# Performance work log

Measured on AMD Instinct MI355X. Metric: run time of the kernel, lower is better.

The kernel has to match this reference:

```python
"""Hybrid diffusion / flow-matching backbone: DEPTH interleaved layers over latent tokens with an un-noised context prefix.

Layer i uses token mixer (i mod 2): 0 = multi-head latent attention (low-rank KV, decoupled 2-D axial rotary key),
1 = multi-scale centred pooling mixer (PoolFormer style). Every layer is followed by a PEER product-key expert FFN.
Each sub-layer: h = x*(1+scale)+shift (adaLN from SiLU(c) or SiLU(c_ctx)), x <- LayerNorm(alpha*x + gate*sublayer(h)).

Inputs:  x (BATCH, SEQ, D_MODEL), c (BATCH, D_MODEL), ctx (BATCH, CTX_LEN, D_MODEL), c_ctx (D_MODEL,), plus weights.
Output:  latent stream (BATCH, SEQ, D_MODEL).
"""
import jax, jax.numpy as jnp
from jax import lax

D_MODEL = 1024
BATCH = 2
SEQ = 8192
DEPTH = 4

GRID_W = 64
CTX_LEN = 256
N_MIXERS = 2
N_MLA_LAYERS = (DEPTH + N_MIXERS - 1) // N_MIXERS
N_POOL_LAYERS = DEPTH // N_MIXERS
MLA_HEADS = 8
QK_NOPE_DIM = 128
QK_ROPE_DIM = 64
V_HEAD_DIM = 128
Q_LORA_RANK = 384
KV_LORA_RANK = 256
MLA_IN_DIM = Q_LORA_RANK + KV_LORA_RANK + QK_ROPE_DIM
ROPE_THETA = 10000.0
Q_BLOCK = 128
POOL_WINDOWS = (2, 4, 8, 16)
N_POOL_GROUPS = 4
POOL_GROUP_DIM = D_MODEL // N_POOL_GROUPS
PEER_HEADS = 8
PEER_N_KEYS = 128
PEER_N_EXPERTS = PEER_N_KEYS * PEER_N_KEYS
PEER_QUERY_DIM = 256
PEER_HALF = PEER_QUERY_DIM // 2
PEER_TOPK = 16
PEER_BLOCK = 128
LN_EPS = 1e-5
RMS_EPS = 1e-6
DEEPNORM_ALPHA = (2.0 * DEPTH) ** 0.25
DEEPNORM_BETA = (8.0 * DEPTH) ** -0.25
N_MOD = 6


def _layernorm(x, g, b):
    xf = x.astype(jnp.float32)
    mu = jnp.mean(xf, axis=-1, keepdims=True)
    var = jnp.mean(jnp.square(xf - mu), axis=-1, keepdims=True)
    return ((xf - mu) * lax.rsqrt(var + LN_EPS) * g + b).astype(x.dtype)


def _rmsnorm(x, g):
    xf = x.astype(jnp.float32)
    return (xf * lax.rsqrt(jnp.mean(jnp.square(xf), axis=-1, keepdims=True) + RMS_EPS) * g).astype(x.dtype)


def _axial_rope_tables(n_tokens):
    rows_n = n_tokens // GRID_W
    row = jnp.repeat(jnp.arange(rows_n), GRID_W).astype(jnp.float32)
    col = jnp.tile(jnp.arange(GRID_W), rows_n).astype(jnp.float32)
    n_freq = QK_ROPE_DIM // 4
    freqs = ROPE_THETA ** (-jnp.arange(n_freq, dtype=jnp.float32) / n_freq)
    ang = jnp.concatenate([row[:, None] * freqs, col[:, None] * freqs], axis=-1)
    return jnp.cos(ang), jnp.sin(ang)


def _apply_rope(x, cos, sin):
    half = x.shape[-1] // 2
    xf = x.astype(jnp.float32)
    x1, x2 = xf[..., :half], xf[..., half:]
    return jnp.concatenate([x1 * cos - x2 * sin, x1 * sin + x2 * cos], axis=-1).astype(x.dtype)


def _block_attention(q, k, v):
    b, s, h, dk = q.shape
    scale = dk ** -0.5
    qb = q.reshape(b, s // Q_BLOCK, Q_BLOCK, h, dk).transpose(1, 0, 2, 3, 4)

    def one(qblk):
        sc = jnp.einsum('bqhd,bkhd->bhqk', qblk, k, preferred_element_type=jnp.float32) * scale
        p = jax.nn.softmax(sc, axis=-1).astype(v.dtype)
        return jnp.einsum('bhqk,bkhd->bqhd', p, v)

    o = lax.map(one, qb)
    return o.transpose(1, 0, 2, 3, 4).reshape(b, s, h * v.shape[-1])


def _mla_qkv(h, rope, w_in, q_norm_g, kv_norm_g, w_uq, w_ukv, with_queries):
    b, l, _ = h.shape
    z = h @ w_in
    c_q = z[..., :Q_LORA_RANK]
    c_kv = z[..., Q_LORA_RANK:Q_LORA_RANK + KV_LORA_RANK]
    k_rope = z[..., Q_LORA_RANK + KV_LORA_RANK:]
    kv = (_rmsnorm(c_kv, kv_norm_g) @ w_ukv).reshape(b, l, MLA_HEADS, QK_NOPE_DIM + V_HEAD_DIM)
    k_nope, v = kv[..., :QK_NOPE_DIM], kv[..., QK_NOPE_DIM:]
    if rope is not None:
        cos, sin = rope
        k_rope = _apply_rope(k_rope, cos, sin)
    k = jnp.concatenate([k_nope, jnp.broadcast_to(k_rope[:, :, None, :], (b, l, MLA_HEADS, QK_ROPE_DIM))], axis=-1)
    if not with_queries:
        return None, k, v
    q = (_rmsnorm(c_q, q_norm_g) @ w_uq).reshape(b, l, MLA_HEADS, QK_NOPE_DIM + QK_ROPE_DIM)
    q_nope, q_rope = q[..., :QK_NOPE_DIM], q[..., QK_NOPE_DIM:]
    if rope is not None:
        q_rope = _apply_rope(q_rope, cos[:, None, :], sin[:, None, :])
    return jnp.concatenate([q_nope, q_rope], axis=-1), k, v


def _centred_mean_minus_self(x, window):
    b, l, ch = x.shape
    xf = x.astype(jnp.float32)
    cs = jnp.concatenate([jnp.zeros((b, 1, ch), jnp.float32), jnp.cumsum(xf, axis=1)], axis=1)
    t = jnp.arange(l)
    lo = jnp.clip(t - window // 2, 0, l)
    hi = jnp.clip(t + window // 2, 0, l)
    tot = jnp.take(cs, hi, axis=1) - jnp.take(cs, lo, axis=1)
    cnt = (hi - lo).astype(jnp.float32)[None, :, None]
    return (tot / cnt - xf).astype(x.dtype)


def _pool_mixer(h, w_in, w_grp, scale, w_out):
    b, l, _ = h.shape
    zg = (h @ w_in).reshape(b, l, N_POOL_GROUPS, POOL_GROUP_DIM)
    pooled = jnp.stack([_centred_mean_minus_self(zg[:, :, g], POOL_WINDOWS[g]) for g in range(N_POOL_GROUPS)], axis=2)
    y = jnp.einsum('blgc,gcd->blgd', pooled, w_grp).reshape(b, l, D_MODEL) * scale
    return y @ w_out


def _peer(h, w_q, k1, k2, u_tab, v_tab):
    b, l, d = h.shape
    q = (h @ w_q).reshape(b, l, PEER_HEADS, 2, PEER_HALF)
    s1 = jnp.einsum('blhc,hnc->blhn', q[..., 0, :], k1, preferred_element_type=jnp.float32)
    s2 = jnp.einsum('blhc,hnc->blhn', q[..., 1, :], k2, preferred_element_type=jnp.float32)
    v1, i1 = lax.top_k(s1, PEER_TOPK)
    v2, i2 = lax.top_k(s2, PEER_TOPK)
    cand_s = (v1[..., :, None] + v2[..., None, :]).reshape(b, l, PEER_HEADS, PEER_TOPK * PEER_TOPK)
    cand_i = (i1[..., :, None] * PEER_N_KEYS + i2[..., None, :]).reshape(b, l, PEER_HEADS, PEER_TOPK * PEER_TOPK)
    top_s, pos = lax.top_k(cand_s, PEER_TOPK)
    idx = jnp.take_along_axis(cand_i, pos, axis=-1)
    g = jax.nn.softmax(top_s, axis=-1).astype(h.dtype)
    n_blk = (b * l) // PEER_BLOCK
    n_sel = PEER_HEADS * PEER_TOPK
    hb = h.reshape(n_blk, PEER_BLOCK, d)
    ib = idx.reshape(n_blk, PEER_BLOCK, n_sel)
    gb = g.reshape(n_blk, PEER_BLOCK, n_sel)

    def one(args):
        hx, ix, gx = args
        u = jnp.take(u_tab, ix, axis=0)
        a = jax.nn.gelu(jnp.einsum('ted,td->te', u, hx), approximate=False)
        vv = jnp.take(v_tab, ix, axis=0)
        return jnp.einsum('te,ted->td', gx * a, vv)

    return lax.map(one, (hb, ib, gb)).reshape(b, l, d)


def _post_norm(x, y, gate, g, b):
    return _layernorm(DEEPNORM_ALPHA * x + gate * y, g, b)


def setup_inputs(seed: int = 0) -> dict:
    key = jax.random.key(seed)
    ks = jax.random.split(key, 24)
    nrm = lambda k, shp, s: jax.random.normal(k, shp, jnp.float32) * s
    D = D_MODEL
    return {
        "x": nrm(ks[0], (BATCH, SEQ, D), 1.0),
        "c": nrm(ks[1], (BATCH, D), 1.0),
        "ctx": nrm(ks[2], (BATCH, CTX_LEN, D), 1.0),
        "c_ctx": nrm(ks[3], (D,), 1.0),
        "w_mod": nrm(ks[4], (DEPTH, D, N_MOD * D), 0.5 * D ** -0.5),
        "b_mod": nrm(ks[5], (DEPTH, N_MOD * D), 0.02),
        "ln_g": 1.0 + nrm(ks[6], (DEPTH, 2, D), 0.05),
        "ln_b": nrm(ks[7], (DEPTH, 2, D), 0.02),
        "mla_w_in": nrm(ks[8], (N_MLA_LAYERS, D, MLA_IN_DIM), D ** -0.5),
        "mla_q_norm": 1.0 + nrm(ks[9], (N_MLA_LAYERS, Q_LORA_RANK), 0.05),
        "mla_kv_norm": 1.0 + nrm(ks[10], (N_MLA_LAYERS, KV_LORA_RANK), 0.05),
        "mla_w_uq": nrm(ks[11], (N_MLA_LAYERS, Q_LORA_RANK, MLA_HEADS * (QK_NOPE_DIM + QK_ROPE_DIM)), Q_LORA_RANK ** -0.5),
        "mla_w_ukv": nrm(ks[12], (N_MLA_LAYERS, KV_LORA_RANK, MLA_HEADS * (QK_NOPE_DIM + V_HEAD_DIM)), KV_LORA_RANK ** -0.5),
        "mla_w_o": nrm(ks[13], (N_MLA_LAYERS, MLA_HEADS * V_HEAD_DIM, D), DEEPNORM_BETA * (MLA_HEADS * V_HEAD_DIM) ** -0.5),
        "pool_w_in": nrm(ks[14], (N_POOL_LAYERS, D, D), D ** -0.5),
        "pool_w_grp": nrm(ks[15], (N_POOL_LAYERS, N_POOL_GROUPS, POOL_GROUP_DIM, POOL_GROUP_DIM), POOL_GROUP_DIM ** -0.5),
        "pool_scale": 1.0 + nrm(ks[16], (N_POOL_LAYERS, D), 0.1),
        "pool_w_out": nrm(ks[17], (N_POOL_LAYERS, D, D), DEEPNORM_BETA * D ** -0.5),
        "peer_w_q": nrm(ks[18], (DEPTH, D, PEER_HEADS * PEER_QUERY_DIM), D ** -0.5),
        "peer_k1": nrm(ks[19], (DEPTH, PEER_HEADS, PEER_N_KEYS, PEER_HALF), PEER_HALF ** -0.5),
        "peer_k2": nrm(ks[20], (DEPTH, PEER_HEADS, PEER_N_KEYS, PEER_HALF), PEER_HALF ** -0.5),
        "peer_u": nrm(ks[21], (DEPTH, PEER_N_EXPERTS, D), D ** -0.5),
        "peer_v": nrm(ks[22], (DEPTH, PEER_N_EXPERTS, D), DEEPNORM_BETA),
    }


def reference(x, c, ctx, c_ctx, w_mod, b_mod, ln_g, ln_b, mla_w_in, mla_q_norm, mla_kv_norm, mla_w_uq, mla_w_ukv, mla_w_o,
              pool_w_in, pool_w_grp, pool_scale, pool_w_out, peer_w_q, peer_k1, peer_k2, peer_u, peer_v):
    b, s, _ = x.shape
    rope = _axial_rope_tables(s)
    silu_c = jax.nn.silu(c)
    silu_ctx = jax.nn.silu(c_ctx)
    for i in range(DEPTH):
        mixer = i % N_MIXERS
        j = i // N_MIXERS
        ctx_needed = any(k % N_MIXERS == 0 for k in range(i + 1, DEPTH))
        ml = (silu_c @ w_mod[i] + b_mod[i])[:, None, :]
        mc = silu_ctx @ w_mod[i] + b_mod[i]
        sh1, sc1, g1, sh2, sc2, g2 = jnp.split(ml, N_MOD, axis=-1)
        csh1, csc1, cg1, csh2, csc2, cg2 = jnp.split(mc, N_MOD, axis=-1)
        hx = x * (1.0 + sc1) + sh1
        hc = ctx * (1.0 + csc1) + csh1
        if mixer == 0:
            w = (mla_w_in[j], mla_q_norm[j], mla_kv_norm[j], mla_w_uq[j], mla_w_ukv[j])
            q, k, v = _mla_qkv(hx, rope, *w, True)
            qc, kc, vc = _mla_qkv(hc, None, *w, ctx_needed)
            y = _block_attention(q, jnp.concatenate([k, kc], axis=1), jnp.concatenate([v, vc], axis=1)) @ mla_w_o[j]
            if ctx_needed:
                yc = _block_attention(qc, kc, vc) @ mla_w_o[j]
        else:
            w = (pool_w_in[j], pool_w_grp[j], pool_scale[j], pool_w_out[j])
            y = _pool_mixer(hx, *w)
            if ctx_needed:
                yc = _pool_mixer(hc, *w)
        pw = (peer_w_q[i], peer_k1[i], peer_k2[i], peer_u[i], peer_v[i])
        x = _post_norm(x, y, g1, ln_g[i, 0], ln_b[i, 0])
        x = _post_norm(x, _peer(x * (1.0 + sc2) + sh2, *pw), g2, ln_g[i, 1], ln_b[i, 1])
        if ctx_needed:
            ctx = _post_norm(ctx, yc, cg1, ln_g[i, 0], ln_b[i, 0])
            ctx = _post_norm(ctx, _peer(ctx * (1.0 + csc2) + csh2, *pw), cg2, ln_g[i, 1], ln_b[i, 1])
    return x
```

## Files before the change

### kernel.hip

```cpp
#include <hip/hip_runtime.h>
#include <hip/hip_cooperative_groups.h>
#include <cstdio>
#include <cstdint>
#include <cstring>
namespace cg = cooperative_groups;

#ifndef MK_ONE_LAUNCH
#define MK_ONE_LAUNCH 1
#endif

#ifndef PROBE_PH
#define PROBE_PH -1
#endif
#ifndef PROBE_N
#define PROBE_N 0
#endif
#ifndef PROBE_MODE
#define PROBE_MODE 0
#endif
#define DEV __device__ __forceinline__
#define PHASE __device__ __forceinline__
typedef _Float16 hf;
typedef _Float16 h2v __attribute__((ext_vector_type(2)));
typedef _Float16 h4v __attribute__((ext_vector_type(4)));
typedef _Float16 h8v __attribute__((ext_vector_type(8)));
typedef short s4v __attribute__((ext_vector_type(4)));
typedef float f4v __attribute__((ext_vector_type(4)));
typedef float f16v __attribute__((ext_vector_type(16)));
typedef unsigned u4v __attribute__((ext_vector_type(4)));
typedef int i4v __attribute__((ext_vector_type(4)));
typedef float f2v __attribute__((ext_vector_type(2)));

constexpr int DM = 1024, NB = 2, SEQ = 8192, DEPTH = 4, CTXL = 256;
constexpr int NTOK = NB * SEQ;
constexpr int NCTX = NB * CTXL;
constexpr int MALL = NTOK + NCTX;
constexpr int TKV = SEQ + CTXL;
constexpr int NH = 8, DK = 192, DV = 128;
constexpr int NEXP = 16384;
constexpr float ALPHA = 1.681792830507429f;
constexpr float LN_EPS = 1e-5f, RMS_EPS = 1e-6f;
constexpr int NTHR = 512;

constexpr size_t al256(size_t x) { return (x + 255) & ~(size_t)255; }
constexpr size_t OFF_BAR = 0;
constexpr size_t OFF_MOD = 16384;
constexpr size_t OFF_ROPE = OFF_MOD + al256((size_t)4 * 3 * 6144 * 4);
constexpr size_t OFF_X = OFF_ROPE + (size_t)2 * 8192 * 32 * 4;
constexpr size_t SZ_A32 = (size_t)MALL * 1024 * 4, SZ_A16 = (size_t)MALL * 1024 * 2;
constexpr size_t OFF_H = OFF_X + SZ_A32;
constexpr size_t OFF_Z = OFF_H + SZ_A16;
constexpr size_t OFF_ATT = OFF_Z + SZ_A16;
constexpr size_t OFF_Y = OFF_ATT + SZ_A16;
constexpr size_t OFF_PQ = OFF_Y + SZ_A16;
constexpr size_t OFF_Q = OFF_PQ + 2 * SZ_A16;
constexpr size_t OFF_QC = OFF_Q + (size_t)NB * NH * SEQ * DK * 2;
constexpr size_t OFF_K = OFF_QC + (size_t)NB * NH * CTXL * DK * 2;
constexpr size_t OFF_KR = OFF_K + (size_t)NB * NH * TKV * 128 * 2;
constexpr size_t OFF_V = OFF_KR + (size_t)NB * TKV * 64 * 2;
constexpr size_t OFF_IDX = OFF_V + (size_t)NB * NH * TKV * DV * 2;
constexpr size_t OFF_G = OFF_IDX + (size_t)MALL * 128 * 4;
constexpr size_t OFF_WIN = OFF_G + (size_t)MALL * 128 * 4;
constexpr size_t OFF_WUQ = OFF_WIN + (size_t)2 * 768 * 1024 * 2;
constexpr size_t OFF_WUKV = OFF_WUQ + (size_t)2 * 1536 * 384 * 2;
constexpr size_t OFF_WO = OFF_WUKV + (size_t)2 * 2048 * 256 * 2;
constexpr size_t OFF_PWIN = OFF_WO + (size_t)2 * 1024 * 1024 * 2;
constexpr size_t OFF_PGRP = OFF_PWIN + (size_t)2 * 1024 * 1024 * 2;
constexpr size_t OFF_PWOUT = OFF_PGRP + (size_t)2 * 1024 * 256 * 2;
constexpr size_t OFF_PEERWQ = OFF_PWOUT + (size_t)2 * 1024 * 1024 * 2;
constexpr size_t OFF_K1 = OFF_PEERWQ + (size_t)4 * 2048 * 1024 * 2;
constexpr size_t OFF_K2 = OFF_K1 + (size_t)4 * 8 * 128 * 128 * 2;
constexpr size_t OFF_U8 = OFF_K2 + (size_t)4 * 8 * 128 * 128 * 2;
constexpr size_t OFF_V8 = OFF_U8 + (size_t)4 * NEXP * 1024;
constexpr size_t OFF_SU = OFF_V8 + (size_t)4 * NEXP * 1024;
constexpr size_t OFF_SV = OFF_SU + (size_t)4 * NEXP * 4;
constexpr size_t OFF_PD = OFF_SV + (size_t)4 * NEXP * 4;
constexpr size_t OFF_W = OFF_PD + (size_t)8 * MALL * 128 * 4;
constexpr size_t OFF_RSSP = OFF_W + (size_t)MALL * 128 * 4;
constexpr size_t WS_END = OFF_RSSP + (size_t)MALL * 8 * 4;

struct TJob { const float* src; hf* dst; const float* gs; int K, N, Npad, tile0; };
constexpr int NJOBS = 28;
struct Params {
  const float* in[23];
  float* out;
  char* ws;
  TJob jobs[NJOBS];
  int njobs, ntiles, pad0, pad1;
};
typedef const __attribute__((address_space(4))) Params* PP;
enum { I_X = 0, I_C, I_CTX, I_CCTX, I_WMOD, I_BMOD, I_LNG, I_LNB, I_MWIN, I_MQN, I_MKVN, I_MWUQ, I_MWUKV, I_MWO, I_PWIN, I_PGRP, I_PSCALE, I_PWOUT, I_EWQ, I_EK1, I_EK2, I_EU, I_EV };

DEV int get_tid() { int t = __builtin_amdgcn_workitem_id_x(); asm volatile("" : "+v"(t)); return t; }
DEV int crow(int r, int hi) { return (r & 3) + 8 * (r >> 2) + 4 * hi; }
DEV float wave_sum(float v) {
#pragma unroll
  for (int o = 32; o > 0; o >>= 1) v += __shfl_xor(v, o);
  return v;
}
DEV float dot8(h8v a, h8v b, float c) {
  const h2v* pa = (const h2v*)&a; const h2v* pb = (const h2v*)&b;
#pragma unroll
  for (int i = 0; i < 4; ++i) c = __builtin_amdgcn_fdot2(pa[i], pb[i], c, false);
  return c;
}
DEV float silu(float x) { return x / (1.f + __expf(-x)); }

constexpr int G_BM = 256, G_BN = 128, G_BK = 64;
constexpr int LDS_A_BYTES = G_BM * G_BK * 2, LDS_B_BYTES = G_BN * G_BK * 2;
constexpr int G_STAGES = 3;
constexpr int LDS_RS_OFF = G_STAGES * (LDS_A_BYTES + LDS_B_BYTES);
constexpr int NQL = 6;
constexpr int LDS_ATT = 2 * 16384 + 2 * 24576 + 2048 + 8 * NQL * 1024, LDS_GEMM = LDS_RS_OFF + 2048;
constexpr int LDS_TOTAL = LDS_ATT > LDS_GEMM ? LDS_ATT : LDS_GEMM;
DEV int swz(int row, int ch) { return row * 128 + ((ch ^ ((row >> 1) & 7)) << 4); }


DEV h4v pack4(float a, float b, float c, float d) { h4v t; t[0] = (hf)a; t[1] = (hf)b; t[2] = (hf)c; t[3] = (hf)d; return t; }
struct EpiStore {
  hf* out; int ldo; const float* cscale;
  DEV void operator()(const f16v (&acc)[2][2], int m0, int n0, int wr, int wc, int r32, int hi, float*, char* stage) const {
    const int cb = n0 + wc * 64 + 4 * hi, lane = r32 + 32 * hi;
    f4v cs[2][4];
#pragma unroll
    for (int ni = 0; ni < 2; ++ni)
#pragma unroll
      for (int g = 0; g < 4; ++g) { cs[ni][g] = (f4v){1.f, 1.f, 1.f, 1.f}; if (cscale) cs[ni][g] = *(const f4v*)(cscale + cb + ni * 32 + g * 8); }
#pragma unroll
    for (int mi = 0; mi < 2; ++mi) {
#pragma unroll
      for (int ni = 0; ni < 2; ++ni)
#pragma unroll
        for (int g = 0; g < 4; ++g)
          *(h4v*)(stage + r32 * 144 + (ni * 32 + g * 8 + 4 * hi) * 2) = pack4(acc[ni][mi][4 * g] * cs[ni][g][0], acc[ni][mi][4 * g + 1] * cs[ni][g][1], acc[ni][mi][4 * g + 2] * cs[ni][g][2], acc[ni][mi][4 * g + 3] * cs[ni][g][3]);
      asm volatile("s_waitcnt lgkmcnt(0)" ::: "memory");
      hf* dst = out + (size_t)(m0 + wr * 64 + mi * 32 + (lane >> 3)) * ldo + n0 + wc * 64 + (lane & 7) * 8;
#pragma unroll
      for (int i = 0; i < 4; ++i) { const h8v v = *(const h8v*)(stage + (i * 8 + (lane >> 3)) * 144 + (lane & 7) * 16); *(h8v*)(dst + (size_t)(i * 8) * ldo) = v; }
      asm volatile("s_waitcnt lgkmcnt(0)" ::: "memory");
    }
  }
};
struct EpiZ {
  hf* Z; hf* KR; const float* cosT; const float* sinT; float* RSSP;
  DEV void operator()(const f16v (&acc)[2][2], int m0, int n0, int wr, int wc, int r32, int hi, float* rsl, char*) const {
    const int cb = n0 + wc * 64 + 4 * hi;
#pragma unroll
    for (int mi = 0; mi < 2; ++mi) { float q = 0.f;
#pragma unroll
      for (int ni = 0; ni < 2; ++ni)
#pragma unroll
        for (int r = 0; r < 16; ++r) q = fmaf(acc[ni][mi][r], acc[ni][mi][r], q);
      { auto rr = __builtin_amdgcn_permlane32_swap(__float_as_uint(q), __float_as_uint(q), false, false); q = __uint_as_float(rr[0]) + __uint_as_float(rr[1]); }
      if (hi == 0) rsl[wc * 256 + wr * 64 + mi * 32 + r32] = q; }
    __syncthreads();
    { const int t = get_tid(); if (t < 256) RSSP[(size_t)(m0 + t) * 8 + (n0 >> 7)] = rsl[t] + rsl[256 + t]; }
#pragma unroll
    for (int mi = 0; mi < 2; ++mi) {
      const int row = m0 + wr * 64 + mi * 32 + r32;
      hf* dst = Z + (size_t)row * 768 + cb;
#pragma unroll
      for (int ni = 0; ni < 2; ++ni)
#pragma unroll
        for (int g = 0; g < 4; ++g) *(h4v*)(dst + ni * 32 + g * 8) = pack4(acc[ni][mi][4 * g], acc[ni][mi][4 * g + 1], acc[ni][mi][4 * g + 2], acc[ni][mi][4 * g + 3]);
      if (n0 + wc * 64 == 640) {
        int bt; const bool rope = row < NTOK; const int s = row & 8191;
        if (rope) bt = (row >> 13) * TKV + s; else { const int rr = row - NTOK; bt = (rr >> 8) * TKV + SEQ + (rr & 255); }
        hf* d = KR + (size_t)bt * 64 + 4 * hi;
#pragma unroll
        for (int g = 0; g < 4; ++g) {
          f4v c = {1.f, 1.f, 1.f, 1.f}, sn = {0.f, 0.f, 0.f, 0.f};
          if (rope) { c = *(const f4v*)(cosT + s * 32 + g * 8 + 4 * hi); sn = *(const f4v*)(sinT + s * 32 + g * 8 + 4 * hi); }
          float o1[4], o2[4];
#pragma unroll
          for (int i = 0; i < 4; ++i) { const float x1 = acc[0][mi][4 * g + i], x2 = acc[1][mi][4 * g + i]; o1[i] = x1 * c[i] - x2 * sn[i]; o2[i] = x1 * sn[i] + x2 * c[i]; }
          *(h4v*)(d + g * 8) = pack4(o1[0], o1[1], o1[2], o1[3]); *(h4v*)(d + 32 + g * 8) = pack4(o2[0], o2[1], o2[2], o2[3]);
        }
      }
    }
  }
};
struct EpiQ {
  hf* Q; hf* Qc; const float* cosT; const float* sinT; const float* RSSP;
  DEV void operator()(const f16v (&acc)[2][2], int m0, int n0, int wr, int wc, int r32, int hi, float*, char*) const {
    const int cc = (n0 + wc * 64) >> 6, head = cc / 3, part = cc - head * 3;
#pragma unroll
    for (int mi = 0; mi < 2; ++mi) {
      const int lr = wr * 64 + mi * 32 + r32, row = m0 + lr; const float* pp = RSSP + (size_t)row * 8; const float sc = rsqrtf((pp[0] + pp[1] + pp[2]) * (1.f / 384.f) + RMS_EPS);
      hf* dst; const bool rope = (part == 2) && (row < NTOK); const int s = row & 8191;
      if (row < NTOK) dst = Q + ((size_t)((row >> 13) * NH + head) * SEQ + s) * DK;
      else { const int rr = row - NTOK; dst = Qc + ((size_t)((rr >> 8) * NH + head) * CTXL + (rr & 255)) * DK; }
      dst += part * 64 + 4 * hi;
#pragma unroll
      for (int g = 0; g < 4; ++g) {
        f4v c = {1.f, 1.f, 1.f, 1.f}, sn = {0.f, 0.f, 0.f, 0.f};
        if (rope) { c = *(const f4v*)(cosT + s * 32 + g * 8 + 4 * hi); sn = *(const f4v*)(sinT + s * 32 + g * 8 + 4 * hi); }
        float o1[4], o2[4];
#pragma unroll
        for (int i = 0; i < 4; ++i) { const float x1 = acc[0][mi][4 * g + i] * sc, x2 = acc[1][mi][4 * g + i] * sc; o1[i] = x1 * c[i] - x2 * sn[i]; o2[i] = x1 * sn[i] + x2 * c[i]; }
        *(h4v*)(dst + g * 8) = pack4(o1[0], o1[1], o1[2], o1[3]); *(h4v*)(dst + 32 + g * 8) = pack4(o2[0], o2[1], o2[2], o2[3]);
      }
    }
  }
};
struct EpiKV {
  hf* Kb; long voff; const float* RSSP;
  DEV void operator()(const f16v (&acc)[2][2], int m0, int n0, int wr, int wc, int r32, int hi, float*, char*) const {
    const int cc = (n0 + wc * 64) >> 6, head = cc >> 2, part = cc & 3;
    hf* basep = Kb + (part >= 2 ? voff : 0l) + (part & 1) * 64 + 4 * hi;
#pragma unroll
    for (int mi = 0; mi < 2; ++mi) {
      const int lr = wr * 64 + mi * 32 + r32, row = m0 + lr; const float* pp = RSSP + (size_t)row * 8; const float sc = rsqrtf((pp[3] + pp[4]) * (1.f / 256.f) + RMS_EPS);
      int b, t;
      if (row < NTOK) { b = row >> 13; t = row & 8191; } else { const int rr = row - NTOK; b = rr >> 8; t = SEQ + (rr & 255); }
      hf* d = basep + ((size_t)(b * NH + head) * TKV + t) * 128;
#pragma unroll
      for (int ni = 0; ni < 2; ++ni)
#pragma unroll
        for (int g = 0; g < 4; ++g) *(h4v*)(d + ni * 32 + g * 8) = pack4(acc[ni][mi][4 * g] * sc, acc[ni][mi][4 * g + 1] * sc, acc[ni][mi][4 * g + 2] * sc, acc[ni][mi][4 * g + 3] * sc);
    }
  }
};

DEV void glds16(const hf* src, char* lds_dst) { __builtin_amdgcn_global_load_lds((const unsigned*)src, (unsigned __attribute__((address_space(3)))*)lds_dst, 16, 0, 0); }
template <class Epi>
PHASE void gemm_phase(const hf* A, int lda, const hf* Bt, int ldb, int M, int N, int K, int group_k, const Epi& epi, char* lds, int bid, int nblk, bool dry) {
  const int ntn = N / G_BN, ntm = M / G_BM, x = bid & 7, nx8 = nblk >> 3;
  const int myM = (ntm - x + 7) >> 3, nitems = myM * ntn;
  if (bid >= nx8 * 8) return;
  const int tid = get_tid(), wid = tid >> 6, lane = tid & 63, r32 = lane & 31, hi = lane >> 5;
  const int wr = wid >> 1, wc = wid & 1;
  char* As = lds; char* Bs = lds + G_STAGES * LDS_A_BYTES;
  char* adst = As + (wid * 32) * 128; char* bdst = Bs + (wid * 16) * 128;
  char* stage = wid < 7 ? As + 2 * LDS_A_BYTES + wid * 4608 : Bs + 2 * LDS_B_BYTES;
  const int nk = K / G_BK;
  const hf* ag[4]; const hf* bg[2];
#define G_PTRS(m0_, n0_) do { const hf* Ap_ = A + (group_k ? ((n0_) / group_k) * group_k : 0);                                                             \
    _Pragma("unroll") for (int j = 0; j < 4; ++j) { const int r = wid * 32 + j * 8 + (lane >> 3), c = (lane & 7) ^ ((r >> 1) & 7); ag[j] = Ap_ + (size_t)((m0_) + r) * lda + c * 8; } \
    _Pragma("unroll") for (int j = 0; j < 2; ++j) { const int r = wid * 16 + j * 8 + (lane >> 3), c = (lane & 7) ^ ((r >> 1) & 7); bg[j] = Bt + (size_t)((n0_) + r) * ldb + c * 8; } } while (0)
#define G_ISSUE(buf, ko) do { if (dry && PROBE_MODE == 2) break; _Pragma("unroll") for (int j = 0; j < 4; ++j) glds16(ag[j] + (ko), adst + (buf) * LDS_A_BYTES + j * 1024); \
    _Pragma("unroll") for (int j = 0; j < 2; ++j) glds16(bg[j] + (ko), bdst + (buf) * LDS_B_BYTES + j * 1024); } while (0)
  int li = bid >> 3;
  if (li >= nitems) return;
  int m0, n0;
  { const int q = li / ntn, nt = li - q * ntn; m0 = (x + 8 * q) * G_BM; n0 = nt * G_BN; }
  G_PTRS(m0, n0); G_ISSUE(0, 0); if (nk > 1) G_ISSUE(1, G_BK);
  for (;;) {
    f16v acc[2][2];
#pragma unroll
    for (int i = 0; i < 2; ++i)
#pragma unroll
      for (int j = 0; j < 2; ++j)
#pragma unroll
        for (int r = 0; r < 16; ++r) acc[i][j][r] = 0.f;
    int cur = 0;
    for (int kt = 0; kt < nk; ++kt) {
      if (kt + 1 < nk) asm volatile("s_waitcnt vmcnt(6) lgkmcnt(0)" ::: "memory"); else asm volatile("s_waitcnt vmcnt(0) lgkmcnt(0)" ::: "memory");
      __builtin_amdgcn_s_barrier();
      asm volatile("" ::: "memory");
      if (kt + 2 < nk) { const int nb = cur == 0 ? 2 : cur - 1; G_ISSUE(nb, (kt + 2) * G_BK); }
      const char* Ab = As + cur * LDS_A_BYTES; const char* Bb = Bs + cur * LDS_B_BYTES;
      if (!(dry && PROBE_MODE == 3))
#pragma unroll
      for (int ks = 0; ks < 4; ++ks) {
        const int ch = ks * 2 + hi;
        const h8v a0 = *(const h8v*)(Ab + swz(wr * 64 + r32, ch)), a1 = *(const h8v*)(Ab + swz(wr * 64 + 32 + r32, ch));
        const h8v b0 = *(const h8v*)(Bb + swz(wc * 64 + r32, ch)), b1 = *(const h8v*)(Bb + swz(wc * 64 + 32 + r32, ch));
        acc[0][0] = __builtin_amdgcn_mfma_f32_32x32x16_f16(b0, a0, acc[0][0], 0, 0, 0);
        acc[0][1] = __builtin_amdgcn_mfma_f32_32x32x16_f16(b0, a1, acc[0][1], 0, 0, 0);
        acc[1][0] = __builtin_amdgcn_mfma_f32_32x32x16_f16(b1, a0, acc[1][0], 0, 0, 0);
        acc[1][1] = __builtin_amdgcn_mfma_f32_32x32x16_f16(b1, a1, acc[1][1], 0, 0, 0);
      }
      cur = cur == 2 ? 0 : cur + 1;
    }
    asm volatile("s_waitcnt lgkmcnt(0)" ::: "memory");
    __syncthreads();
    const int cm0 = m0, cn0 = n0;
    li += nx8;
    const bool more = li < nitems;
    if (more) { const int q = li / ntn, nt = li - q * ntn; m0 = (x + 8 * q) * G_BM; n0 = nt * G_BN; G_PTRS(m0, n0); G_ISSUE(0, 0); if (nk > 1) G_ISSUE(1, G_BK); }
    if (dry && PROBE_MODE == 1) { float sink = 0.f;
#pragma unroll
      for (int i = 0; i < 2; ++i)
#pragma unroll
        for (int j = 0; j < 2; ++j)
#pragma unroll
          for (int r = 0; r < 16; ++r) sink += acc[i][j][r];
      if (sink == 1.2345e-30f) *(float*)(lds + LDS_RS_OFF) = sink; }
    else epi(acc, cm0, cn0, wr, wc, r32, hi, (float*)(lds + LDS_RS_OFF), stage);
    if (!more) break;
  }
#undef G_PTRS
#undef G_ISSUE
  __syncthreads();
}

constexpr int SHM_V = 64 * DV * 2, SHM_K = 64 * DK * 2;
#define KSWZ(row, colB) ((row) * 384 + ((colB) ^ (((row) & 7) << 4)))
#define SBAR() __builtin_amdgcn_sched_barrier(0)
constexpr float ATT_SCALE = 0.07216878364870322f;
constexpr float ATT_THR = 8.f;

DEV unsigned cvtpk(float lo, float hi) { h2v t; t.x = (hf)lo; t.y = (hf)hi; return *(unsigned*)&t; }

DEV void partialSM(f16v& p0, f16v& p1, float& m_reg, float& mn, float& alpha) {
  constexpr float C = ATT_SCALE * 1.4426950408889634f;
  float pmax = p0[0];
#pragma unroll
  for (int r = 1; r < 16; ++r) pmax = fmaxf(pmax, p0[r]);
#pragma unroll
  for (int r = 0; r < 16; ++r) pmax = fmaxf(pmax, p1[r]);
  { auto rr = __builtin_amdgcn_permlane32_swap(__float_as_uint(pmax), __float_as_uint(pmax), false, false);
    pmax = fmaxf(__uint_as_float(rr[0]), __uint_as_float(rr[1])); }
  if (__builtin_expect(__all(pmax - m_reg <= ATT_THR / ATT_SCALE), 1)) { mn = m_reg; alpha = 1.f; }
  else { mn = fmaxf(m_reg, pmax); alpha = __builtin_amdgcn_exp2f((m_reg - mn) * C); m_reg = mn; }
  const float mnC = -mn * C;
#pragma unroll
  for (int r = 0; r < 16; ++r) p0[r] = fmaf(p0[r], C, mnC);
#pragma unroll
  for (int r = 0; r < 16; ++r) p1[r] = fmaf(p1[r], C, mnC);
#pragma unroll
  for (int r = 0; r < 16; ++r) p0[r] = __builtin_amdgcn_exp2f(p0[r]);
}
DEV void finishSM(f16v& p0, f16v& p1, float alpha, float& l_reg, h8v& pa0, h8v& pa1, h8v& pa2, h8v& pa3) {
#pragma unroll
  for (int r = 0; r < 16; ++r) p1[r] = __builtin_amdgcn_exp2f(p1[r]);
  float ps = 0.f;
#pragma unroll
  for (int r = 0; r < 16; ++r) ps += p0[r];
#pragma unroll
  for (int r = 0; r < 16; ++r) ps += p1[r];
  { auto rr = __builtin_amdgcn_permlane32_swap(__float_as_uint(ps), __float_as_uint(ps), false, false);
    ps = __uint_as_float(rr[0]) + __uint_as_float(rr[1]); }
  l_reg = l_reg * alpha + ps;
#define PK4(P, BASE, OUT) do { unsigned a0 = cvtpk(P[BASE + 0], P[BASE + 1]), a1 = cvtpk(P[BASE + 2], P[BASE + 3]);   \
    unsigned b0 = cvtpk(P[BASE + 4], P[BASE + 5]), b1 = cvtpk(P[BASE + 6], P[BASE + 7]);                              \
    auto r0 = __builtin_amdgcn_permlane32_swap(a0, b0, false, false); auto r1 = __builtin_amdgcn_permlane32_swap(a1, b1, false, false); \
    u4v w = {r0[0], r1[0], r0[1], r1[1]}; OUT = *reinterpret_cast<h8v*>(&w); } while (0)
  PK4(p0, 0, pa0); PK4(p0, 8, pa1); PK4(p1, 0, pa2); PK4(p1, 8, pa3);
#undef PK4
}
DEV void qkt(f16v& p0, f16v& p1, const char* Ks, const h8v* qr, const char* qrl, int r32, int hi) {
#pragma unroll
  for (int r = 0; r < 16; ++r) { p0[r] = 0.f; p1[r] = 0.f; }
#pragma unroll
  for (int d0 = 0; d0 < 12; ++d0) {
    const int cb = (d0 * 16 + hi * 8) * 2;
    const h8v b0 = *reinterpret_cast<const h8v*>(Ks + KSWZ(r32, cb));
    const h8v b1 = *reinterpret_cast<const h8v*>(Ks + KSWZ(32 + r32, cb));
    const h8v q = d0 < 12 - NQL ? qr[d0 < 12 - NQL ? d0 : 0] : *reinterpret_cast<const h8v*>(qrl + (d0 - (12 - NQL)) * 1024);
    p0 = __builtin_amdgcn_mfma_f32_32x32x16_f16(b0, q, p0, 0, 0, 0);
    p1 = __builtin_amdgcn_mfma_f32_32x32x16_f16(b1, q, p1, 0, 0, 0);
  }
}
DEV int v_st(int k, int c) { const int kk = (k & ~0xC) | ((k & 4) << 1) | ((k & 8) >> 1); return ((kk >> 3) * 4 + (c >> 5)) * 512 + ((kk & 7) * 32 + (c & 31)) * 2; }
DEV int v_rd_base(int lane) { return ((lane & 3) << 3) | (((lane >> 2) & 3) << 6) | (((lane >> 4) & 1) << 5) | (((lane >> 5) & 1) << 8); }
constexpr int v_rd_off(int d0, int ks, int half) { return d0 * 512 + ks * 4096 + half * 2048; }
template <int OFF> DEV s4v tr_read(int vb) {
  s4v r; asm volatile("ds_read_b64_tr_b16 %0, %1 offset:%2" : "=&v"(r) : "v"(vb), "i"(OFF) : "memory"); return r;
}
template <int D0> DEV void pv_one(f16v& od, int vb, h8v pa0, h8v pa1, h8v pa2, h8v pa3) {
  const s4v l0 = tr_read<v_rd_off(D0, 0, 0)>(vb), h0 = tr_read<v_rd_off(D0, 0, 1)>(vb), l1 = tr_read<v_rd_off(D0, 1, 0)>(vb), h1 = tr_read<v_rd_off(D0, 1, 1)>(vb);
  const s4v l2 = tr_read<v_rd_off(D0, 2, 0)>(vb), h2 = tr_read<v_rd_off(D0, 2, 1)>(vb), l3 = tr_read<v_rd_off(D0, 3, 0)>(vb), h3 = tr_read<v_rd_off(D0, 3, 1)>(vb);
  asm volatile("s_waitcnt lgkmcnt(0)" ::: "memory"); SBAR();
#define PKV(L, H) ({ s4v l_ = (L), h_ = (H); short __attribute__((ext_vector_type(8))) t_ = {l_[0], l_[1], l_[2], l_[3], h_[0], h_[1], h_[2], h_[3]}; *reinterpret_cast<h8v*>(&t_); })
  od = __builtin_amdgcn_mfma_f32_32x32x16_f16(pa0, PKV(l0, h0), od, 0, 0, 0);
  od = __builtin_amdgcn_mfma_f32_32x32x16_f16(pa1, PKV(l1, h1), od, 0, 0, 0);
  od = __builtin_amdgcn_mfma_f32_32x32x16_f16(pa2, PKV(l2, h2), od, 0, 0, 0);
  od = __builtin_amdgcn_mfma_f32_32x32x16_f16(pa3, PKV(l3, h3), od, 0, 0, 0);
#undef PKV
}
DEV void pv_d0(f16v* o, int vb, h8v pa0, h8v pa1, h8v pa2, h8v pa3) {
  pv_one<0>(o[0], vb, pa0, pa1, pa2, pa3); pv_one<1>(o[1], vb, pa0, pa1, pa2, pa3); pv_one<2>(o[2], vb, pa0, pa1, pa2, pa3); pv_one<3>(o[3], vb, pa0, pa1, pa2, pa3);
}

DEV void attn_body(const hf* __restrict__ Qb, const hf* __restrict__ Kh, const hf* __restrict__ Rh, const hf* __restrict__ Vh, hf* __restrict__ Ob, int seq, char* lds) {
  const int tid = get_tid(), wid = tid >> 6, lane = tid & 63, r32 = lane & 31, hi = lane >> 5;
  char* V_lds = lds; char* K_lds = lds + 2 * SHM_V;
  float* wsm = (float*)(lds + 2 * SHM_V + 2 * SHM_K) + wid * 64; float* li_l = wsm; float* al_l = wsm + 32;
  float m_reg = -1e30f, l_reg = 0.f; f16v o[4]; h8v qr[12 - NQL];
  char* qrl = lds + 2 * SHM_V + 2 * SHM_K + 2048 + wid * (NQL * 1024) + lane * 16;
#pragma unroll
  for (int d = 0; d < 4; ++d)
#pragma unroll
    for (int r = 0; r < 16; ++r) o[d][r] = 0.f;
  const hf* Qw = Qb + (size_t)(wid * 32 + r32) * DK + hi * 8;
#pragma unroll
  for (int d0 = 0; d0 < 12 - NQL; ++d0) qr[d0] = *(const h8v*)(Qw + d0 * 16);
#pragma unroll
  for (int d0 = 12 - NQL; d0 < 12; ++d0) *(h8v*)(qrl + (d0 - (12 - NQL)) * 1024) = *(const h8v*)(Qw + d0 * 16);
  const int sr = tid >> 4, sc = (tid & 15) * 8, vst0 = v_st(sr, sc), vst1 = v_st(32 + sr, sc);
  const int krow = tid >> 3, kch = tid & 7, kst = KSWZ(krow, kch * 16);
  const int vb0 = (int)(uintptr_t)V_lds + v_rd_base(lane);
  const hf* Vg = Vh + (size_t)sr * DV + sc; const hf* Kg = Kh + (size_t)krow * 128 + kch * 8; const hf* Rg = Rh + (size_t)krow * 64 + kch * 8;
  h8v vs0, vs1, ks0, ks1, ks2;
#define SLOAD(k0) do { vs0 = *(const h8v*)(Vg + (size_t)(k0) * DV); vs1 = *(const h8v*)(Vg + (size_t)((k0) + 32) * DV); \
    ks0 = *(const h8v*)(Kg + (size_t)(k0) * 128); ks1 = *(const h8v*)(Kg + (size_t)(k0) * 128 + 64); ks2 = *(const h8v*)(Rg + (size_t)(k0) * 64); } while (0)
#define SWRITE(b) do { *(h8v*)(V_lds + (b) * SHM_V + vst0) = vs0; *(h8v*)(V_lds + (b) * SHM_V + vst1) = vs1;          \
    *(h8v*)(K_lds + (b) * SHM_K + kst) = ks0; *(h8v*)(K_lds + (b) * SHM_K + kst + 128) = ks1; *(h8v*)(K_lds + (b) * SHM_K + kst + 256) = ks2; } while (0)
#define RESC(a) do { if (__any((a) < 1.f)) { if (hi == 0) al_l[r32] = (a); asm volatile("s_waitcnt lgkmcnt(0)" ::: "memory"); \
    _Pragma("unroll") for (int d = 0; d < 4; ++d) _Pragma("unroll") for (int r = 0; r < 16; ++r) o[d][r] *= al_l[crow(r, hi)]; } } while (0)
  f16v pA0, pA1, pB0, pB1; float mnA, mnB, alA, alB; h8v pa0, pa1, pa2, pa3; const int NT = seq / 64;
  SLOAD(0); SWRITE(0); __syncthreads();
  qkt(pA0, pA1, K_lds, qr, qrl, r32, hi); partialSM(pA0, pA1, m_reg, mnA, alA);
  SLOAD(64);
  SWRITE(1); __syncthreads();
  for (int j = 1; j + 1 < NT; j += 2) {
    SBAR(); qkt(pB0, pB1, K_lds + SHM_K, qr, qrl, r32, hi);
    finishSM(pA0, pA1, alA, l_reg, pa0, pa1, pa2, pa3); SBAR();
    SLOAD((j + 1) * 64); SBAR();
    pv_d0(o, vb0, pa0, pa1, pa2, pa3); partialSM(pB0, pB1, m_reg, mnB, alB);
    __syncthreads(); SWRITE(0);
    RESC(alB); __syncthreads();
    SBAR(); qkt(pA0, pA1, K_lds, qr, qrl, r32, hi);
    finishSM(pB0, pB1, alB, l_reg, pa0, pa1, pa2, pa3); SBAR();
    SLOAD((j + 2) * 64); SBAR();
    pv_d0(o, vb0 + SHM_V, pa0, pa1, pa2, pa3); partialSM(pA0, pA1, m_reg, mnA, alA);
    __syncthreads(); SWRITE(1);
    RESC(alA); __syncthreads();
  }
  SBAR(); qkt(pB0, pB1, K_lds + SHM_K, qr, qrl, r32, hi);
  finishSM(pA0, pA1, alA, l_reg, pa0, pa1, pa2, pa3); SBAR();
  pv_d0(o, vb0, pa0, pa1, pa2, pa3); partialSM(pB0, pB1, m_reg, mnB, alB);
  __syncthreads(); RESC(alB);
  finishSM(pB0, pB1, alB, l_reg, pa0, pa1, pa2, pa3); SBAR();
  pv_d0(o, vb0 + SHM_V, pa0, pa1, pa2, pa3);
  if (hi == 0) li_l[r32] = l_reg; asm volatile("s_waitcnt lgkmcnt(0)" ::: "memory");
  float rli[16];
#pragma unroll
  for (int r = 0; r < 16; ++r) rli[r] = __builtin_amdgcn_rcpf(li_l[crow(r, hi)]);
  hf* Ow = Ob + (size_t)(wid * 32) * 1024;
#pragma unroll
  for (int r = 0; r < 16; ++r) { const int orow = crow(r, hi);
#pragma unroll
    for (int d0 = 0; d0 < 4; ++d0) Ow[(size_t)orow * 1024 + d0 * 32 + r32] = (hf)(o[d0][r] * rli[r]); }
  __syncthreads();
#undef SLOAD
#undef SWRITE
#undef RESC
}

PHASE void attn_phase(PP p, bool with_ctx, char* lds, int bid, int nblk) {
  const hf* Q = (const hf*)(p->ws + OFF_Q); const hf* Qc = (const hf*)(p->ws + OFF_QC);
  const hf* Kb = (const hf*)(p->ws + OFF_K); const hf* KR = (const hf*)(p->ws + OFF_KR); const hf* Vb = (const hf*)(p->ws + OFF_V); hf* O = (hf*)(p->ws + OFF_ATT);
  const int nx = NB * NH * (SEQ / 256), nitems = nx + (with_ctx ? NB * NH : 0);
  for (int it = bid; it < nitems; it += nblk) {
    const bool isx = it < nx;
    const int rnd = it >> 8, w = it & 255;
    const int bh = isx ? (w & 7) + 8 * rnd : it - nx, qb = isx ? (w >> 3) : 0;
    const int b = bh >> 3, h = bh & 7, koff = isx ? 0 : SEQ, seq = isx ? TKV : CTXL;
    const hf* Qp = isx ? Q + ((size_t)bh * SEQ + qb * 256) * DK : Qc + (size_t)bh * CTXL * DK;
    const size_t orow = isx ? (size_t)(b * SEQ + qb * 256) : (size_t)(NTOK + b * CTXL);
    attn_body(Qp, Kb + ((size_t)bh * TKV + koff) * 128, KR + ((size_t)b * TKV + koff) * 64, Vb + ((size_t)bh * TKV + koff) * DV, O + orow * 1024 + h * DV, seq, lds);
  }
}

DEV void ln_row(float (&v)[16], int lane, const float* lg, const float* lb, float* xo, hf* ho, const float* sc, const float* sh) {
  float s = 0.f;
#pragma unroll
  for (int i = 0; i < 16; ++i) s += v[i];
  const float mean = wave_sum(s) * (1.f / 1024.f);
  float q = 0.f;
#pragma unroll
  for (int i = 0; i < 16; ++i) { const float d = v[i] - mean; q += d * d; }
  const float rstd = rsqrtf(wave_sum(q) * (1.f / 1024.f) + LN_EPS);
#pragma unroll
  for (int hh = 0; hh < 2; ++hh) {
    const int c0 = hh * 512 + lane * 8;
    float xn[8];
#pragma unroll
    for (int i = 0; i < 8; ++i) xn[i] = (v[hh * 8 + i] - mean) * rstd * lg[c0 + i] + lb[c0 + i];
    if (xo) { *(f4v*)(xo + c0) = (f4v){xn[0], xn[1], xn[2], xn[3]}; *(f4v*)(xo + c0 + 4) = (f4v){xn[4], xn[5], xn[6], xn[7]}; }
    if (ho) { h8v t;
#pragma unroll
      for (int i = 0; i < 8; ++i) t[i] = (hf)(xn[i] * (1.f + sc[c0 + i]) + sh[c0 + i]);
      *(h8v*)(ho + c0) = t; }
  }
}
DEV const float* modp(PP p, int layer, int row, int chunk) { const int mi = row < NTOK ? (row >> 13) : 2; return (const float*)(p->ws + OFF_MOD) + ((size_t)(layer * 3 + mi) * 6 + chunk) * 1024; }

PHASE void ln_phase(PP p, int layer, int which, int M, int bid, int nblk, bool dry) {
  const int wid = get_tid() >> 6, lane = get_tid() & 63;
  float* X = (float*)(p->ws + OFF_X); const hf* Y = (const hf*)(p->ws + OFF_Y); hf* H = (hf*)(p->ws + OFF_H);
  const float* lg = p->in[I_LNG] + (size_t)(layer * 2 + which) * 1024; const float* lb = p->in[I_LNB] + (size_t)(layer * 2 + which) * 1024;
  const bool last = which == 1 && layer == DEPTH - 1;
  for (int row = bid * 8 + wid; row < M; row += nblk * 8) {
    const float* gate = modp(p, layer, row, which ? 5 : 2);
    const float* shn = which ? modp(p, last ? layer : layer + 1, row, 0) : modp(p, layer, row, 3);
    const float* scn = which ? modp(p, last ? layer : layer + 1, row, 1) : modp(p, layer, row, 4);
    float v[16];
#pragma unroll
    for (int hh = 0; hh < 2; ++hh) {
      const int c0 = hh * 512 + lane * 8;
      const f4v x0 = *(const f4v*)(X + (size_t)row * 1024 + c0), x1 = *(const f4v*)(X + (size_t)row * 1024 + c0 + 4);
      const h8v y = *(const h8v*)(Y + (size_t)row * 1024 + c0);
#pragma unroll
      for (int i = 0; i < 4; ++i) { v[hh * 8 + i] = ALPHA * x0[i] + gate[c0 + i] * (float)y[i]; v[hh * 8 + 4 + i] = ALPHA * x1[i] + gate[c0 + 4 + i] * (float)y[4 + i]; }
    }
    float* xo = dry ? (float*)nullptr : (last ? p->out + (size_t)row * 1024 : X + (size_t)row * 1024);
    hf* ho = (dry || last) ? (hf*)nullptr : H + (size_t)row * 1024;
    ln_row(v, lane, lg, lb, xo, ho, scn, shn);
  }
}

PHASE void pool_phase(PP p, int M, int bid, int nblk) {
  const hf* Z = (const hf*)(p->ws + OFF_Z); hf* P = (hf*)(p->ws + OFF_ATT);
  const long total = (long)M * 128;
  for (long idx = (long)bid * NTHR + get_tid(); idx < total; idx += (long)nblk * NTHR) {
    const int row = (int)(idx >> 7), ch = (int)(idx & 127), g = ch >> 5, half = 1 << g;
    int base, L, t;
    if (row < NTOK) { base = row & ~8191; L = SEQ; t = row & 8191; } else { const int rr = row - NTOK; base = NTOK + (rr & ~255); L = CTXL; t = rr & 255; }
    const int lo = max(t - half, 0), hi = min(t + half, L);
    float s[8] = {0, 0, 0, 0, 0, 0, 0, 0};
    for (int u = lo; u < hi; ++u) { const h8v z = *(const h8v*)(Z + (size_t)(base + u) * 1024 + ch * 8);
#pragma unroll
      for (int i = 0; i < 8; ++i) s[i] += (float)z[i]; }
    const h8v zs = *(const h8v*)(Z + (size_t)row * 1024 + ch * 8); const float inv = 1.f / (float)(hi - lo);
    h8v o;
#pragma unroll
    for (int i = 0; i < 8; ++i) o[i] = (hf)(s[i] * inv - (float)zs[i]);
    *(h8v*)(P + (size_t)row * 1024 + ch * 8) = o;
  }
}

DEV unsigned pack_key(float f, unsigned id, unsigned mask) { const unsigned u = __float_as_uint(f); const unsigned m = u ^ ((u & 0x80000000u) ? 0xFFFFFFFFu : 0x80000000u); return (m & ~mask) | id; }
DEV float unpack_val(unsigned key, unsigned mask) { const unsigned m = key & ~mask; const unsigned u = (m & 0x80000000u) ? (m ^ 0x80000000u) : ~m; return __uint_as_float(u); }
DEV void cas(unsigned& a, unsigned& b) { const unsigned mx = a > b ? a : b, mn = a > b ? b : a; a = mx; b = mn; }
template <int N> DEV void bitonic_sort_desc(unsigned (&k)[N]) {
#pragma unroll
  for (int size = 2; size <= N; size <<= 1)
#pragma unroll
    for (int stride = size >> 1; stride > 0; stride >>= 1)
#pragma unroll
      for (int i = 0; i < N; ++i) { const int j = i ^ stride; if (j > i) { if ((i & size) == 0) cas(k[i], k[j]); else cas(k[j], k[i]); } }
}
DEV void bitonic_merge16(unsigned (&k)[16]) {
#pragma unroll
  for (int stride = 8; stride > 0; stride >>= 1)
#pragma unroll
    for (int i = 0; i < 16; ++i) { const int j = i ^ stride; if (j > i) cas(k[i], k[j]); }
}
DEV void merge_top16(unsigned (&a)[16], const unsigned (&b)[16]) {
#pragma unroll
  for (int i = 0; i < 16; ++i) { const unsigned y = b[15 - i]; a[i] = a[i] > y ? a[i] : y; }
  bitonic_merge16(a);
}
DEV void local_top16(const f16v (&acc)[4], int hi, unsigned (&outk)[16]) {
  unsigned g[16], t[16];
#pragma unroll
  for (int mt = 0; mt < 4; ++mt) {
#pragma unroll
    for (int r = 0; r < 16; ++r) t[r] = pack_key(acc[mt][r], (unsigned)(mt * 32 + (r & 3) + 8 * (r >> 2) + 4 * hi), 0x7Fu);
    bitonic_sort_desc<16>(t);
    if (mt == 0) {
#pragma unroll
      for (int r = 0; r < 16; ++r) g[r] = t[r];
    } else merge_top16(g, t);
  }
#pragma unroll
  for (int r = 0; r < 16; ++r) outk[r] = g[r];
}

PHASE void topk_phase(PP p, int layer, int M, char* lds, int bid, int nblk) {
  const int tid = get_tid(), wid = tid >> 6, lane = tid & 63, r32 = lane & 31, hi = lane >> 5;
  const hf* PQ = (const hf*)(p->ws + OFF_PQ);
  int* IDX = (int*)(p->ws + OFF_IDX); float* G = (float*)(p->ws + OFF_G);
  const int h = bid & 7, nper = nblk >> 3;
  char* Klds = lds;
  unsigned char* lut = (unsigned char*)lds + 65536 + wid * 2048 + lane * 32;
  if (bid < nper * 8) {
#pragma unroll
    for (int half = 0; half < 2; ++half) {
      const hf* Kg = (const hf*)(p->ws + (half ? OFF_K2 : OFF_K1)) + ((size_t)(layer * NH + h) * 128) * 128;
#pragma unroll
      for (int q = 0; q < 4; ++q) { const int cidx = tid + q * NTHR, row = cidx >> 4, ch = cidx & 15;
        *(h8v*)(Klds + half * 32768 + row * 256 + ((ch ^ (row & 15)) << 4)) = *(const h8v*)(Kg + (size_t)row * 128 + ch * 8); }
    }
  }
  __syncthreads();
  for (int mt256 = bid >> 3; mt256 < M / 256 && bid < nper * 8; mt256 += nper) {
    const int token = mt256 * 256 + wid * 32 + r32;
    unsigned A1[16], A2[16];
#pragma unroll
    for (int half = 0; half < 2; ++half) {
      f16v acc[4];
#pragma unroll
      for (int m = 0; m < 4; ++m)
#pragma unroll
        for (int r = 0; r < 16; ++r) acc[m][r] = 0.f;
      const hf* qp = PQ + (size_t)token * 2048 + h * 256 + half * 128 + hi * 8;
      h8v bq[8];
#pragma unroll
      for (int ks = 0; ks < 8; ++ks) bq[ks] = *(const h8v*)(qp + ks * 16);
#pragma unroll
      for (int ks = 0; ks < 8; ++ks) {
#pragma unroll
        for (int m = 0; m < 4; ++m) {
          const int row = m * 32 + r32;
          const h8v ak = *(const h8v*)(Klds + half * 32768 + row * 256 + (((ks * 2 + hi) ^ (row & 15)) << 4));
          acc[m] = __builtin_amdgcn_mfma_f32_32x32x16_f16(ak, bq[ks], acc[m], 0, 0, 0);
        }
      }
      if (half == 0) local_top16(acc, hi, A1); else local_top16(acc, hi, A2);
    }
    unsigned L[16];
    {
      unsigned Bq[16];
#pragma unroll
      for (int i = 0; i < 16; ++i) { auto rr = __builtin_amdgcn_permlane32_swap(A1[i], A2[i], false, false); L[i] = rr[0]; Bq[i] = rr[1]; }
      merge_top16(L, Bq);
    }
    float f1[16], f2[16];
    {
      unsigned pk1 = 0, pk2 = 0, w1[4], w2[4];
#pragma unroll
      for (int i = 0; i < 16; ++i) {
        auto rr = __builtin_amdgcn_permlane32_swap(L[i], L[i], false, false);
        const unsigned k1 = rr[0], k2 = rr[1];
        f1[i] = unpack_val(k1, 0x7Fu); f2[i] = unpack_val(k2, 0x7Fu);
        pk1 |= (k1 & 0x7Fu) << (8 * (i & 3)); pk2 |= (k2 & 0x7Fu) << (8 * (i & 3));
        if ((i & 3) == 3) { w1[i >> 2] = pk1; w2[i >> 2] = pk2; pk1 = 0; pk2 = 0; }
      }
      *(u4v*)(lut) = (u4v){w1[0], w1[1], w1[2], w1[3]}; *(u4v*)(lut + 16) = (u4v){w2[0], w2[1], w2[2], w2[3]};
    }
    unsigned c[64];
    {
      int n = 0;
#pragma unroll
      for (int a = 0; a < 16; ++a)
#pragma unroll
        for (int b = 0; b < 16; ++b) if ((a + 1) * (b + 1) <= 16) { c[n] = pack_key(f1[a] + f2[b], (unsigned)(a * 16 + b), 0xFFu); ++n; }
#pragma unroll
      for (int i = 50; i < 64; ++i) c[i] = 0u;
    }
    unsigned T[16];
    {
      unsigned t[16];
#pragma unroll
      for (int grp = 0; grp < 4; ++grp) {
#pragma unroll
        for (int r = 0; r < 16; ++r) t[r] = c[grp * 16 + r];
        bitonic_sort_desc<16>(t);
        if (grp == 0) {
#pragma unroll
          for (int r = 0; r < 16; ++r) T[r] = t[r];
        } else merge_top16(T, t);
      }
    }
    float sv[16]; const float mx = unpack_val(T[0], 0xFFu); float den = 0.f;
#pragma unroll
    for (int i = 0; i < 16; ++i) { sv[i] = __expf(unpack_val(T[i], 0xFFu) - mx); den += sv[i]; }
    const float rden = 1.f / den;
    asm volatile("s_waitcnt lgkmcnt(0)" ::: "memory");
    if (hi == 0) {
      int* ip = IDX + (size_t)token * 128 + h * 16; float* gp = G + (size_t)token * 128 + h * 16;
#pragma unroll
      for (int i = 0; i < 16; ++i) {
        const unsigned id = T[i] & 0xFFu; const int a = id >> 4, b = id & 15;
        const int i1 = lut[a], i2 = lut[16 + b];
        ip[i] = i1 * 128 + i2; gp[i] = sv[i] * rden;
      }
    }
  }
}

DEV float gelu_exact(float x) { return 0.5f * x * (1.f + erff(x * 0.7071067811865476f)); }

struct XRole { int lx, nlx, rank, cnt; };
constexpr int CTL_WORDS = 8;
#define LAS3 __attribute__((address_space(3)))
DEV XRole get_role(PP p, char* lds, int bid, int nblk, bool one_launch) {
  XRole r;
  if (!one_launch) { r.lx = bid & 7; r.nlx = 8; r.rank = bid >> 3; r.cnt = (nblk + 7 - (bid & 7)) >> 3; return r; }
  volatile LAS3 unsigned* st = (volatile LAS3 unsigned*)(lds + LDS_TOTAL);
  if (__builtin_amdgcn_workitem_id_x() == 0 && st[7] == 0u) {
    unsigned* bar = (unsigned*)(p->ws + OFF_BAR); const unsigned x = st[3];
    unsigned lx = 0, nlx = 0, cnt = 1;
    for (unsigned j = 0; j < 16; ++j) { const unsigned c = __hip_atomic_load(&bar[256 + 64 * j], __ATOMIC_RELAXED, __HIP_MEMORY_SCOPE_AGENT); if (c > 0u) { if (j < x) ++lx; ++nlx; } if (j == x) cnt = c > 0u ? c : 1u; }
    st[4] = lx; st[5] = nlx > 0u ? nlx : 1u; st[6] = cnt; st[7] = 1u;
  }
  __syncthreads();
  r.lx = (int)st[4]; r.nlx = (int)st[5]; r.cnt = (int)st[6]; r.rank = (int)st[2];
  return r;
}
DEV void fp8x16_to_f32(u4v d, float (&o)[16]) {
#pragma unroll
  for (int q = 0; q < 4; ++q) { const f2v lo = __builtin_amdgcn_cvt_pk_f32_fp8((int)d[q], false), hi = __builtin_amdgcn_cvt_pk_f32_fp8((int)d[q], true); o[4 * q] = lo[0]; o[4 * q + 1] = lo[1]; o[4 * q + 2] = hi[0]; o[4 * q + 3] = hi[1]; }
}
template <int CTRL> DEV float dpp_mov(float v) { return __builtin_bit_cast(float, __builtin_amdgcn_update_dpp(0, __builtin_bit_cast(int, v), CTRL, 0xF, 0xF, true)); }
PHASE void peer_u_phase(PP p, int layer, int M, const XRole r, int bid, int nblk) {
  const int tid = get_tid(), wid = tid >> 6, lane = tid & 63, g = lane >> 3, c = lane & 7;
  const hf* H = (const hf*)(p->ws + OFF_H); const int* IDX = (const int*)(p->ws + OFF_IDX);
  const int t0 = r.rank * 8 + wid, step = r.cnt * 8;
  const int slot_out = g * 16 + ((c & 4) ? 8 : 0) + ((c & 1) ? 4 : 0) + ((c & 2) ? 2 : 0);
  for (int s = r.lx; s < 8; s += r.nlx) {
    const __amdgpu_buffer_rsrc_t rs = __builtin_amdgcn_make_buffer_rsrc((void*)(p->ws + OFF_U8 + ((size_t)(layer * 8 + s) * NEXP) * 128), 0, NEXP * 128, 0x00020000);
    float* PDs = (float*)(p->ws + OFF_PD) + (size_t)s * MALL * 128 + slot_out;
    const hf* Hs = H + s * 128 + c * 16;
    int eA[16]; u4v dA[16], dB[16]; h8v hA0, hA1, hB0, hB1;
#define U_LOADE(E, tok) do { const i4v* ip_ = (const i4v*)(IDX + (size_t)(tok) * 128 + g * 16); _Pragma("unroll") for (int q = 0; q < 4; ++q) { const i4v t_ = ip_[q]; E[4 * q] = t_[0]; E[4 * q + 1] = t_[1]; E[4 * q + 2] = t_[2]; E[4 * q + 3] = t_[3]; } } while (0)
#define U_ISSUE(D, E, H0, H1, tok) do { _Pragma("unroll") for (int i = 0; i < 16; ++i) D[i] = __builtin_amdgcn_raw_buffer_load_b128(rs, E[i] * 128 + c * 16, 0, 0); \
    H0 = *(const h8v*)(Hs + (size_t)(tok) * 1024); H1 = *(const h8v*)(Hs + (size_t)(tok) * 1024 + 8); } while (0)
#define U_COMPUTE(D, H0, H1, tok) do { const h2v* hp0_ = (const h2v*)&H0; const h2v* hp1_ = (const h2v*)&H1; float pd[16];                        \
    _Pragma("unroll") for (int i = 0; i < 16; ++i) { float a = 0.f;                                                                                  \
      _Pragma("unroll") for (int q = 0; q < 4; ++q) { const int dw = (int)D[i][q];                                                                   \
        a = __builtin_amdgcn_fdot2(__builtin_amdgcn_cvt_scalef32_pk_f16_fp8(dw, 1.0f, false), q < 2 ? hp0_[2 * q] : hp1_[2 * q - 4], a, false);     \
        a = __builtin_amdgcn_fdot2(__builtin_amdgcn_cvt_scalef32_pk_f16_fp8(dw, 1.0f, true), q < 2 ? hp0_[2 * q + 1] : hp1_[2 * q - 3], a, false); } \
      pd[i] = a; }                                                                                                                                    \
    float r8[8], r4[4], r2[2];                                                                                                                        \
    _Pragma("unroll") for (int k = 0; k < 8; ++k) { const float keep = (c & 4) ? pd[8 + k] : pd[k], send = (c & 4) ? pd[k] : pd[8 + k]; r8[k] = keep + dpp_mov<0x141>(send); } \
    _Pragma("unroll") for (int k = 0; k < 4; ++k) { const float keep = (c & 1) ? r8[4 + k] : r8[k], send = (c & 1) ? r8[k] : r8[4 + k]; r4[k] = keep + dpp_mov<0xB1>(send); }  \
    _Pragma("unroll") for (int k = 0; k < 2; ++k) { const float keep = (c & 2) ? r4[2 + k] : r4[k], send = (c & 2) ? r4[k] : r4[2 + k]; r2[k] = keep + dpp_mov<0x4E>(send); }  \
    *(f2v*)(PDs + (size_t)(tok) * 128) = (f2v){r2[0], r2[1]}; } while (0)
    if (t0 < M) { U_LOADE(eA, t0); U_ISSUE(dA, eA, hA0, hA1, t0); }
    if (t0 + step < M) U_LOADE(eA, t0 + step);
    for (int token = t0; token < M; token += 2 * step) {
      if (token + step < M) U_ISSUE(dB, eA, hB0, hB1, token + step);
      if (token + 2 * step < M) U_LOADE(eA, token + 2 * step);
      U_COMPUTE(dA, hA0, hA1, token);
      if (token + step >= M) break;
      if (token + 2 * step < M) U_ISSUE(dA, eA, hA0, hA1, token + 2 * step);
      if (token + 3 * step < M) U_LOADE(eA, token + 3 * step);
      U_COMPUTE(dB, hB0, hB1, token + step);
    }
#undef U_LOADE
#undef U_ISSUE
#undef U_COMPUTE
  }
}
PHASE void peer_w_phase(PP p, int layer, int M, int bid, int nblk) {
  const float* PD = (const float*)(p->ws + OFF_PD); const int* IDX = (const int*)(p->ws + OFF_IDX); const float* G = (const float*)(p->ws + OFF_G);
  const float* SU = (const float*)(p->ws + OFF_SU) + (size_t)layer * NEXP; const float* SV = (const float*)(p->ws + OFF_SV) + (size_t)layer * NEXP;
  float* W = (float*)(p->ws + OFF_W);
  const long total = (long)M * 128;
  for (long i = (long)bid * NTHR + get_tid(); i < total; i += (long)nblk * NTHR) {
    float s = 0.f;
#pragma unroll
    for (int k = 0; k < 8; ++k) s += PD[(size_t)k * MALL * 128 + i];
    const int e = IDX[i];
    W[i] = G[i] * gelu_exact(SU[e] * s) * SV[e];
  }
}
PHASE void peer_v_phase(PP p, int layer, int M, const XRole r, int bid, int nblk) {
  const int tid = get_tid(), wid = tid >> 6, lane = tid & 63, g = lane >> 3, c = lane & 7;
  const int* IDX = (const int*)(p->ws + OFF_IDX); const float* W = (const float*)(p->ws + OFF_W);
  const int t0 = r.rank * 8 + wid, step = r.cnt * 8;
  for (int s = r.lx; s < 8; s += r.nlx) {
    const __amdgpu_buffer_rsrc_t rs = __builtin_amdgcn_make_buffer_rsrc((void*)(p->ws + OFF_V8 + ((size_t)(layer * 8 + s) * NEXP) * 128), 0, NEXP * 128, 0x00020000);
    hf* OUTs = (hf*)(p->ws + OFF_Y) + s * 128 + c * 16 + 2 * g;
    int eA[16]; u4v dA[16], dB[16]; float wA[16], wB[16];
#define V_LOADE(E, tok) do { const i4v* ip_ = (const i4v*)(IDX + (size_t)(tok) * 128 + g * 16); _Pragma("unroll") for (int q = 0; q < 4; ++q) { const i4v t_ = ip_[q]; E[4 * q] = t_[0]; E[4 * q + 1] = t_[1]; E[4 * q + 2] = t_[2]; E[4 * q + 3] = t_[3]; } } while (0)
#define V_ISSUE(D, E, WW, tok) do { _Pragma("unroll") for (int i = 0; i < 16; ++i) D[i] = __builtin_amdgcn_raw_buffer_load_b128(rs, E[i] * 128 + c * 16, 0, 0); \
    const f4v* wp_ = (const f4v*)(W + (size_t)(tok) * 128 + g * 16); _Pragma("unroll") for (int q = 0; q < 4; ++q) { const f4v u_ = wp_[q]; WW[4 * q] = u_[0]; WW[4 * q + 1] = u_[1]; WW[4 * q + 2] = u_[2]; WW[4 * q + 3] = u_[3]; } } while (0)
#define V_COMPUTE(D, WW, tok) do { float acc[16];                                                                                                   \
    _Pragma("unroll") for (int j = 0; j < 16; ++j) acc[j] = 0.f;                                                                                     \
    _Pragma("unroll") for (int i = 0; i < 16; ++i) { float vf[16]; fp8x16_to_f32(D[i], vf);                                                          \
      _Pragma("unroll") for (int j = 0; j < 16; ++j) acc[j] = fmaf(WW[i], vf[j], acc[j]); }                                                          \
    float r8[8], r4[4], r2[2];                                                                                                                        \
    _Pragma("unroll") for (int k = 0; k < 8; ++k) { auto rr = __builtin_amdgcn_permlane32_swap(__float_as_uint(acc[k]), __float_as_uint(acc[8 + k]), false, false); r8[k] = __uint_as_float(rr[0]) + __uint_as_float(rr[1]); } \
    _Pragma("unroll") for (int k = 0; k < 4; ++k) { auto rr = __builtin_amdgcn_permlane16_swap(__float_as_uint(r8[k]), __float_as_uint(r8[4 + k]), false, false); r4[k] = __uint_as_float(rr[0]) + __uint_as_float(rr[1]); }   \
    _Pragma("unroll") for (int k = 0; k < 2; ++k) { const float keep = (g & 1) ? r4[2 + k] : r4[k], send = (g & 1) ? r4[k] : r4[2 + k]; r2[k] = keep + dpp_mov<0x128>(send); }                                                    \
    h2v o_; o_[0] = (hf)r2[0]; o_[1] = (hf)r2[1]; *(h2v*)(OUTs + (size_t)(tok) * 1024) = o_; } while (0)
    if (t0 < M) { V_LOADE(eA, t0); V_ISSUE(dA, eA, wA, t0); }
    if (t0 + step < M) V_LOADE(eA, t0 + step);
    for (int token = t0; token < M; token += 2 * step) {
      if (token + step < M) V_ISSUE(dB, eA, wB, token + step);
      if (token + 2 * step < M) V_LOADE(eA, token + 2 * step);
      V_COMPUTE(dA, wA, token);
      if (token + step >= M) break;
      if (token + 2 * step < M) V_ISSUE(dA, eA, wA, token + 2 * step);
      if (token + 3 * step < M) V_LOADE(eA, token + 3 * step);
      V_COMPUTE(dB, wB, token + step);
    }
#undef V_LOADE
#undef V_ISSUE
#undef V_COMPUTE
  }
}

DEV void transpose_tile(const TJob j, int tile, char* lds) {
  float* T = (float*)lds;
  const int tid = get_tid();
  const int ntn = j.Npad / 64, kt = tile / ntn, nt = tile - kt * ntn, k0 = kt * 64, n0 = nt * 64;
#pragma unroll
  for (int jj = 0; jj < 2; ++jj) {
    const int kl = (tid >> 4) + 32 * jj, nl = (tid & 15) * 4;
    f4v v = {0.f, 0.f, 0.f, 0.f};
    if (n0 + nl < j.N) v = *(const f4v*)(j.src + (size_t)(k0 + kl) * j.N + n0 + nl);
    const float gsc = j.gs ? j.gs[k0 + kl] : 1.f;
#pragma unroll
    for (int i = 0; i < 4; ++i) T[(nl + i) * 65 + kl] = v[i] * gsc;
  }
  __syncthreads();
  { const int nl = tid >> 3, kc = (tid & 7) * 8; h8v o;
#pragma unroll
    for (int i = 0; i < 8; ++i) o[i] = (hf)T[nl * 65 + kc + i];
    *(h8v*)(j.dst + (size_t)(n0 + nl) * j.K + k0 + kc) = o; }
  __syncthreads();
}
DEV void convert_f16(const float* __restrict__ src, hf* __restrict__ dst, long n8, int bid, int nblk) {
  for (long i = (long)bid * NTHR + get_tid(); i < n8; i += (long)nblk * NTHR) {
    const f4v a = *(const f4v*)(src + i * 8), b = *(const f4v*)(src + i * 8 + 4);
    h8v o = {(hf)a[0], (hf)a[1], (hf)a[2], (hf)a[3], (hf)b[0], (hf)b[1], (hf)b[2], (hf)b[3]};
    *(h8v*)(dst + i * 8) = o;
  }
}
PHASE void prologue_a(PP p, char* lds, int bid, int nblk) {
  const int tid = get_tid(), wid = tid >> 6, lane = tid & 63;
  {
    float* sin_ = (float*)lds;
    float* red = (float*)lds + 3072;
    for (int i = tid; i < 3072; i += NTHR) { const int v = i >> 10, k = i & 1023; const float x = v < 2 ? p->in[I_C][v * 1024 + k] : p->in[I_CCTX][k]; sin_[i] = silu(x); }
    __syncthreads();
    float* MOD = (float*)(p->ws + OFF_MOD);
    for (int it = bid; it < 4 * 96; it += nblk) {
      const int l = it / 96, cg = it - l * 96, col = cg * 64 + lane;
      const float* w = p->in[I_WMOD] + ((size_t)l * 1024 + wid * 128) * 6144 + col;
      float a0 = 0.f, a1 = 0.f, a2 = 0.f;
#pragma unroll 8
      for (int k = 0; k < 128; ++k) { const float wv = w[(size_t)k * 6144]; const int kk = wid * 128 + k; a0 += sin_[kk] * wv; a1 += sin_[1024 + kk] * wv; a2 += sin_[2048 + kk] * wv; }
      red[(wid * 3 + 0) * 64 + lane] = a0; red[(wid * 3 + 1) * 64 + lane] = a1; red[(wid * 3 + 2) * 64 + lane] = a2;
      __syncthreads();
      if (tid < 192) { const int v = tid >> 6, c = tid & 63; float s = p->in[I_BMOD][(size_t)l * 6144 + cg * 64 + c];
#pragma unroll
        for (int w8 = 0; w8 < 8; ++w8) s += red[(w8 * 3 + v) * 64 + c];
        MOD[((size_t)(l * 3 + v)) * 6144 + cg * 64 + c] = s; }
      __syncthreads();
    }
  }
  for (int it = bid; it < p->ntiles; it += nblk) {
    int jn = 0;
    for (int q = 1; q < p->njobs; ++q) if (it >= p->jobs[q].tile0) jn = q;
    TJob jb; jb.src = p->jobs[jn].src; jb.dst = p->jobs[jn].dst; jb.gs = p->jobs[jn].gs; jb.K = p->jobs[jn].K; jb.N = p->jobs[jn].N; jb.Npad = p->jobs[jn].Npad; jb.tile0 = p->jobs[jn].tile0;
    transpose_tile(jb, it - jb.tile0, lds);
  }
  convert_f16(p->in[I_EK1], (hf*)(p->ws + OFF_K1), (long)4 * 8 * 128 * 128 / 8, bid, nblk);
  convert_f16(p->in[I_EK2], (hf*)(p->ws + OFF_K2), (long)4 * 8 * 128 * 128 / 8, bid, nblk);
  for (int tb = 0; tb < 2; ++tb) {
    const float* src = p->in[tb ? I_EV : I_EU]; unsigned char* dst = (unsigned char*)(p->ws + (tb ? OFF_V8 : OFF_U8)); float* scl = (float*)(p->ws + (tb ? OFF_SV : OFF_SU));
    for (int row = bid * 8 + wid; row < 4 * NEXP; row += nblk * 8) {
      const float* sp = src + (size_t)row * 1024 + lane * 4;
      f4v a[4]; float mx = 0.f;
#pragma unroll
      for (int k = 0; k < 4; ++k) { a[k] = *(const f4v*)(sp + k * 256); mx = fmaxf(mx, fmaxf(fmaxf(fabsf(a[k][0]), fabsf(a[k][1])), fmaxf(fabsf(a[k][2]), fabsf(a[k][3])))); }
#pragma unroll
      for (int o = 32; o > 0; o >>= 1) mx = fmaxf(mx, __shfl_xor(mx, o));
      const float sc = fmaxf(mx, 1e-30f) * (1.f / 448.f), inv = 1.f / sc;
      const int layer = row >> 14, e = row & (NEXP - 1);
#pragma unroll
      for (int k = 0; k < 4; ++k) {
        int w = __builtin_amdgcn_cvt_pk_fp8_f32(a[k][0] * inv, a[k][1] * inv, 0, false); w = __builtin_amdgcn_cvt_pk_fp8_f32(a[k][2] * inv, a[k][3] * inv, w, true);
        const int col = k * 256 + lane * 4;
        *(int*)(dst + ((size_t)(layer * 8 + (col >> 7)) * NEXP + e) * 128 + (col & 127)) = w;
      }
      if (lane == 0) scl[row] = sc;
    }
  }
  {
    float* cosT = (float*)(p->ws + OFF_ROPE); float* sinT = cosT + 8192 * 32;
    for (int i = bid * NTHR + tid; i < 8192 * 32; i += nblk * NTHR) {
      const int s = i >> 5, j = i & 31; const float fr = powf(10000.f, -(float)(j & 15) / 16.f);
      const float pos = (float)(j < 16 ? (s >> 6) : (s & 63)); const float ang = pos * fr;
      cosT[i] = cosf(ang); sinT[i] = sinf(ang);
    }
  }
}
PHASE void prologue_b(PP p, int bid, int nblk) {
  float* X = (float*)(p->ws + OFF_X); hf* H = (hf*)(p->ws + OFF_H);
  const long total = (long)MALL * 128;
  for (long idx = (long)bid * NTHR + get_tid(); idx < total; idx += (long)nblk * NTHR) {
    const int row = (int)(idx >> 7), c0 = (int)(idx & 127) * 8;
    const float* src = row < NTOK ? p->in[I_X] + (size_t)row * 1024 : p->in[I_CTX] + (size_t)(row - NTOK) * 1024;
    const f4v a = *(const f4v*)(src + c0), b = *(const f4v*)(src + c0 + 4);
    *(f4v*)(X + (size_t)row * 1024 + c0) = a; *(f4v*)(X + (size_t)row * 1024 + c0 + 4) = b;
    const float* sh = modp(p, 0, row, 0); const float* sc = modp(p, 0, row, 1);
    h8v o;
#pragma unroll
    for (int i = 0; i < 4; ++i) { o[i] = (hf)(a[i] * (1.f + sc[c0 + i]) + sh[c0 + i]); o[4 + i] = (hf)(b[i] * (1.f + sc[c0 + 4 + i]) + sh[c0 + 4 + i]); }
    *(h8v*)(H + (size_t)row * 1024 + c0) = o;
  }
}

constexpr int NSUB = 11;
constexpr int NPHASE = 2 + NSUB * DEPTH;
DEV void run_phase(PP p, int ph, char* lds, int bid, int nblk, bool dry, bool one_launch) {
  if (ph == 0) { prologue_a(p, lds, bid, nblk); return; }
  if (ph == 1) { prologue_b(p, bid, nblk); return; }
  const int layer = (ph - 2) / NSUB, sub = (ph - 2) - layer * NSUB, j = layer >> 1;
  const int M = layer < 2 ? MALL : NTOK;
  char* ws = p->ws;
  const float* cosT = (const float*)(ws + OFF_ROPE); const float* sinT = cosT + 8192 * 32;
  if (sub >= 4) {
    if (sub == 4) ln_phase(p, layer, 0, M, bid, nblk, dry);
    else if (sub == 5) { EpiStore e{(hf*)(ws + OFF_PQ), 2048, nullptr};
      gemm_phase<EpiStore>((const hf*)(ws + OFF_H), 1024, (const hf*)(ws + OFF_PEERWQ) + (size_t)layer * 2048 * 1024, 1024, M, 2048, 1024, 0, e, lds, bid, nblk, dry); }
    else if (sub == 6) topk_phase(p, layer, M, lds, bid, nblk);
    else if (sub == 7) peer_u_phase(p, layer, M, get_role(p, lds, bid, nblk, one_launch), bid, nblk);
    else if (sub == 8) peer_w_phase(p, layer, M, bid, nblk);
    else if (sub == 9) peer_v_phase(p, layer, M, get_role(p, lds, bid, nblk, one_launch), bid, nblk);
    else ln_phase(p, layer, 1, M, bid, nblk, dry);
    return;
  }
  if ((layer & 1) == 0) {
    if (sub == 0) { EpiZ e{(hf*)(ws + OFF_Z), (hf*)(ws + OFF_KR), cosT, sinT, (float*)(ws + OFF_RSSP)};
      gemm_phase<EpiZ>((const hf*)(ws + OFF_H), 1024, (const hf*)(ws + OFF_WIN) + (size_t)j * 768 * 1024, 1024, MALL, 768, 1024, 0, e, lds, bid, nblk, dry); }
    else if (sub == 1) {
      { EpiQ e{(hf*)(ws + OFF_Q), (hf*)(ws + OFF_QC), cosT, sinT, (const float*)(ws + OFF_RSSP)};
        gemm_phase<EpiQ>((const hf*)(ws + OFF_Z), 768, (const hf*)(ws + OFF_WUQ) + (size_t)j * 1536 * 384, 384, M, 1536, 384, 0, e, lds, bid, nblk, dry); }
      { EpiKV e{(hf*)(ws + OFF_K), (long)((OFF_V - OFF_K) / 2), (const float*)(ws + OFF_RSSP)};
        gemm_phase<EpiKV>((const hf*)(ws + OFF_Z) + 384, 768, (const hf*)(ws + OFF_WUKV) + (size_t)j * 2048 * 256, 256, MALL, 2048, 256, 0, e, lds, bid, nblk, dry); }
    }
    else if (sub == 2) attn_phase(p, layer == 0, lds, bid, nblk);
    else { EpiStore e{(hf*)(ws + OFF_Y), 1024, nullptr};
      gemm_phase<EpiStore>((const hf*)(ws + OFF_ATT), 1024, (const hf*)(ws + OFF_WO) + (size_t)j * 1024 * 1024, 1024, M, 1024, 1024, 0, e, lds, bid, nblk, dry); }
  } else {
    if (sub == 0) { EpiStore e{(hf*)(ws + OFF_Z), 1024, nullptr};
      gemm_phase<EpiStore>((const hf*)(ws + OFF_H), 1024, (const hf*)(ws + OFF_PWIN) + (size_t)j * 1024 * 1024, 1024, M, 1024, 1024, 0, e, lds, bid, nblk, dry); }
    else if (sub == 1) pool_phase(p, M, bid, nblk);
    else if (sub == 2) { EpiStore e{(hf*)(ws + OFF_PQ), 1024, p->in[I_PSCALE] + (size_t)j * 1024};
      gemm_phase<EpiStore>((const hf*)(ws + OFF_ATT), 1024, (const hf*)(ws + OFF_PGRP) + (size_t)j * 1024 * 256, 256, M, 1024, 256, 256, e, lds, bid, nblk, dry); }
    else { EpiStore e{(hf*)(ws + OFF_Y), 1024, nullptr};
      gemm_phase<EpiStore>((const hf*)(ws + OFF_PQ), 1024, (const hf*)(ws + OFF_PWOUT) + (size_t)j * 1024 * 1024, 1024, M, 1024, 1024, 0, e, lds, bid, nblk, dry); }
  }
}


#define XB_TMO      128
#define XB_XCNT(j)  (256  + 64 * (j))
#define XB_XSUB(j)  (1280 + 64 * (j))
#define XB_XGEN(j)  (2304 + 64 * (j))
#define XB_TOP      3328
#define XB_TOPGEN   3392
#define XB_RANK(j)  (3456 + 32 * (j))
#define XCD_BAR_WORDS 4096
#define XB_SPIN_CAP (1u << 22)
#define LAS __attribute__((address_space(3)))
DEV unsigned xb_ld(unsigned* p)              { return __hip_atomic_load(p, __ATOMIC_RELAXED, __HIP_MEMORY_SCOPE_AGENT); }
DEV unsigned xb_add(unsigned* p, unsigned v) { return __hip_atomic_fetch_add(p, v, __ATOMIC_RELAXED, __HIP_MEMORY_SCOPE_AGENT); }
DEV unsigned xb_xcc_id() { return (unsigned)__builtin_amdgcn_s_getreg((3 << 11) | 20) & 0xFu; }
#define XB_SPIN(cond, bar) do { unsigned _sp = 0; while (cond) { __builtin_amdgcn_s_sleep(1); \
    if ((++_sp & 255u) == 0u) { if (xb_ld(&(bar)[XB_TMO])) break; if (_sp > XB_SPIN_CAP) { atomicAdd(&(bar)[XB_TMO], 1u); break; } } } } while (0)
struct XcdBarrier { unsigned* bar; unsigned x; volatile LAS unsigned* st; };
DEV XcdBarrier xcd_barrier_post(unsigned* bar, volatile LAS unsigned* st) {
  XcdBarrier b; b.bar = bar; b.x = xb_xcc_id(); b.st = st;
  if (__builtin_amdgcn_workitem_id_x() == 0) (void)xb_add(&bar[XB_XCNT(b.x)], 1u);
  return b;
}
DEV void xcd_barrier_complete(unsigned* bar, unsigned x, unsigned& nloc, unsigned& nx) {
  const unsigned G = gridDim.x * gridDim.y * gridDim.z;
  unsigned sum, cnt, mine, sp = 0u;
  for (;;) {
    sum = 0u; cnt = 0u; mine = 0u;
#pragma unroll
    for (unsigned j = 0; j < 16; ++j) { const unsigned c = xb_ld(&bar[XB_XCNT(j)]); sum += c; cnt += (c > 0u) ? 1u : 0u; mine = (j == x) ? c : mine; }
    if (sum == G) break;
    __builtin_amdgcn_s_sleep(1);
    if ((++sp & 255u) == 0u) { if (xb_ld(&bar[XB_TMO])) break; if (sp > XB_SPIN_CAP) { atomicAdd(&bar[XB_TMO], 1u); break; } }
  }
  nloc = mine > 0u ? mine : 1u; nx = cnt > 0u ? cnt : 1u;
}
DEV void xcd_barrier(const XcdBarrier& b) {
  asm volatile("s_waitcnt vmcnt(0)" ::: "memory");
  __syncthreads();
  if (__builtin_amdgcn_workitem_id_x() == 0) {
    unsigned* bar = b.bar;
    __builtin_amdgcn_s_waitcnt(0);
    unsigned nloc = b.st[0], nx = b.st[1];
    if (nloc == 0u) { xcd_barrier_complete(bar, b.x, nloc, nx); b.st[0] = nloc; b.st[1] = nx; }
    const unsigned old = xb_add(&bar[XB_XSUB(b.x)], 1u);
    const unsigned gen = old / nloc;
    if (old + 1u == (gen + 1u) * nloc) {
      __builtin_amdgcn_fence(__ATOMIC_RELEASE, "agent");
      asm volatile("s_waitcnt vmcnt(0)" ::: "memory");
      const unsigned og = xb_add(&bar[XB_TOP], 1u);
      const unsigned tg = og / nx;
      if (og + 1u == (tg + 1u) * nx) xb_add(&bar[XB_TOPGEN], 1u);
      else XB_SPIN(xb_ld(&bar[XB_TOPGEN]) == tg, bar);
      __builtin_amdgcn_fence(__ATOMIC_ACQUIRE, "agent");
      xb_add(&bar[XB_XGEN(b.x)], 1u);
      asm volatile("s_waitcnt vmcnt(0)" ::: "memory");
    } else {
      XB_SPIN(xb_ld(&bar[XB_XGEN(b.x)]) == gen, bar);
      __builtin_amdgcn_fence(__ATOMIC_ACQUIRE, "agent");
      asm volatile("s_waitcnt vmcnt(0)" ::: "memory");
    }
  }
  __syncthreads();
}

DEV PP get_params() { PP kp = (PP)__builtin_amdgcn_kernarg_segment_ptr(); asm volatile("" : "+s"(kp)); return kp; }
__global__ void __launch_bounds__(NTHR, 2) mk_kernel(Params p_in_kernarg, int ph_begin, int ph_end) {
  extern __shared__ __attribute__((aligned(16))) char lds[];
  volatile LAS unsigned* st = (volatile LAS unsigned*)(lds + LDS_TOTAL);
  if (__builtin_amdgcn_workitem_id_x() == 0) {
#pragma unroll
    for (int i = 0; i < CTL_WORDS; ++i) st[i] = 0u;
    if (ph_end - ph_begin > 1) { unsigned* bar = (unsigned*)(get_params()->ws + OFF_BAR); const unsigned x = xb_xcc_id(); st[3] = x; st[2] = xb_add(&bar[XB_RANK(x)], 1u); }
  }
  __syncthreads();
  if (ph_end - ph_begin > 1) (void)xcd_barrier_post((unsigned*)(get_params()->ws + OFF_BAR), st);
  for (int ph = ph_begin; ph < ph_end; ++ph) {
    const int reps = (ph == PROBE_PH) ? PROBE_N : 0;
    for (int rep = reps; rep >= 0; --rep) {
      int bid = blockIdx.x, nblk = gridDim.x; asm volatile("" : "+s"(bid), "+s"(nblk));
      run_phase(get_params(), ph, lds, bid, nblk, rep > 0, ph_end - ph_begin > 1);
      if (ph + 1 < ph_end || rep > 0) { if (ph == ph_begin && rep == 0) cg::this_grid().sync(); else { XcdBarrier xb; xb.bar = (unsigned*)(get_params()->ws + OFF_BAR); xb.x = xb_xcc_id(); xb.st = (volatile LAS unsigned*)(lds + LDS_TOTAL); xcd_barrier(xb); } }
    }
  }
}

static void add_job(Params& p, const float* src, hf* dst, const float* gs, int K, int N, int Npad) {
  TJob& j = p.jobs[p.njobs]; j.src = src; j.dst = dst; j.gs = gs; j.K = K; j.N = N; j.Npad = Npad; j.tile0 = p.ntiles;
  p.ntiles += (K / 64) * (Npad / 64); p.njobs++;
}
extern "C" void kernel_launch(void* const* d_in, const int* in_sizes, int n_in, void* d_out, int out_size, void* d_ws, size_t ws_size, hipStream_t stream) {
  static int grid_blocks = 0;
  if (!grid_blocks) {
    if (n_in != 23 || ws_size < WS_END) { fprintf(stderr, "kernel_launch: unexpected inputs (n_in %d, ws %zu < %zu)\n", n_in, ws_size, (size_t)WS_END); return; }
    if (hipFuncSetAttribute((const void*)mk_kernel, hipFuncAttributeMaxDynamicSharedMemorySize, LDS_TOTAL + 32) != hipSuccess) { fprintf(stderr, "kernel_launch: LDS attribute failed\n"); return; }
    int dev = 0, cus = 0, per_cu = 0;
    hipGetDevice(&dev); hipDeviceGetAttribute(&cus, hipDeviceAttributeMultiprocessorCount, dev);
    hipOccupancyMaxActiveBlocksPerMultiprocessor(&per_cu, mk_kernel, NTHR, LDS_TOTAL + 32);
    if (per_cu < 1) { fprintf(stderr, "kernel_launch: occupancy query returned %d\n", per_cu); return; }
    grid_blocks = cus;
  }
  Params p; memset(&p, 0, sizeof(p));
  for (int i = 0; i < 23; ++i) p.in[i] = (const float*)d_in[i];
  p.out = (float*)d_out; p.ws = (char*)d_ws;
  char* ws = (char*)d_ws;
  for (int j = 0; j < 2; ++j) {
    add_job(p, p.in[I_MWIN] + (size_t)j * 1024 * 704, (hf*)(ws + OFF_WIN) + (size_t)j * 768 * 1024, nullptr, 1024, 704, 768);
    add_job(p, p.in[I_MWUQ] + (size_t)j * 384 * 1536, (hf*)(ws + OFF_WUQ) + (size_t)j * 1536 * 384, p.in[I_MQN] + (size_t)j * 384, 384, 1536, 1536);
    add_job(p, p.in[I_MWUKV] + (size_t)j * 256 * 2048, (hf*)(ws + OFF_WUKV) + (size_t)j * 2048 * 256, p.in[I_MKVN] + (size_t)j * 256, 256, 2048, 2048);
    add_job(p, p.in[I_MWO] + (size_t)j * 1024 * 1024, (hf*)(ws + OFF_WO) + (size_t)j * 1024 * 1024, nullptr, 1024, 1024, 1024);
    add_job(p, p.in[I_PWIN] + (size_t)j * 1024 * 1024, (hf*)(ws + OFF_PWIN) + (size_t)j * 1024 * 1024, nullptr, 1024, 1024, 1024);
    add_job(p, p.in[I_PWOUT] + (size_t)j * 1024 * 1024, (hf*)(ws + OFF_PWOUT) + (size_t)j * 1024 * 1024, nullptr, 1024, 1024, 1024);
    for (int g = 0; g < 4; ++g)
      add_job(p, p.in[I_PGRP] + ((size_t)j * 4 + g) * 256 * 256, (hf*)(ws + OFF_PGRP) + ((size_t)j * 1024 + g * 256) * 256, nullptr, 256, 256, 256);
  }
  for (int l = 0; l < 4; ++l)
    add_job(p, p.in[I_EWQ] + (size_t)l * 1024 * 2048, (hf*)(ws + OFF_PEERWQ) + (size_t)l * 2048 * 1024, nullptr, 1024, 2048, 2048);
#if MK_ONE_LAUNCH
  hipMemsetAsync(ws + OFF_BAR, 0, 16384, stream);
  int b = 0, e = NPHASE; void* args[] = {&p, &b, &e};
  hipError_t err = hipLaunchCooperativeKernel((const void*)mk_kernel, dim3(grid_blocks), dim3(NTHR), args, LDS_TOTAL + 32, stream);
  if (err != hipSuccess) fprintf(stderr, "cooperative launch failed: %s\n", hipGetErrorString(err));
#else
  for (int ph = 0; ph < NPHASE; ++ph) hipLaunchKernelGGL(mk_kernel, dim3(grid_blocks), dim3(NTHR), LDS_TOTAL + 32, stream, p, ph, ph + 1);
#endif
}
```

Measured before the change: 5.513 ms.

## Pipeline GEMM fragment loads, DMA attention K/V ring, sliding-window pooling

The GEMM inner loop now double-buffers LDS fragments and spreads the next-stage global-to-LDS loads across the MFMA steps. Attention gets a new body that streams K/V straight into a 3-slot LDS ring with global_load_lds and keeps all Q in registers (NQL=0). The pool mixer becomes a running-sum sliding window over 16-row runs, and the fp8 expert-weight conversion batches four rows per wave with nontemporal loads. Smaller changes add readfirstlane on role fields and buffer pointers, a new K swizzle, and extra probe modes. Together these raise register and LDS pressure and make the code more complex.

```diff
diff --git a/kernel.hip b/kernel.hip
--- a/kernel.hip
+++ b/kernel.hip
@@ -110,10 +110,11 @@
 constexpr int LDS_A_BYTES = G_BM * G_BK * 2, LDS_B_BYTES = G_BN * G_BK * 2;
 constexpr int G_STAGES = 3;
 constexpr int LDS_RS_OFF = G_STAGES * (LDS_A_BYTES + LDS_B_BYTES);
-constexpr int NQL = 6;
-constexpr int LDS_ATT = 2 * 16384 + 2 * 24576 + 2048 + 8 * NQL * 1024, LDS_GEMM = LDS_RS_OFF + 2048;
+constexpr int NQL = 0;
+constexpr int LDS_ATT = 3 * 16384 + 3 * 24576 + 2048 + 8 * NQL * 1024, LDS_GEMM = LDS_RS_OFF + 2048;
 constexpr int LDS_TOTAL = LDS_ATT > LDS_GEMM ? LDS_ATT : LDS_GEMM;
 DEV int swz(int row, int ch) { return row * 128 + ((ch ^ ((row >> 1) & 7)) << 4); }
+DEV void glds16(const hf* src, char* lds_dst) { __builtin_amdgcn_global_load_lds((const unsigned*)src, (unsigned __attribute__((address_space(3)))*)lds_dst, 16, 0, 0); }
 
 
 DEV h4v pack4(float a, float b, float c, float d) { h4v t; t[0] = (hf)a; t[1] = (hf)b; t[2] = (hf)c; t[3] = (hf)d; return t; }
@@ -222,7 +223,6 @@
   }
 };
 
-DEV void glds16(const hf* src, char* lds_dst) { __builtin_amdgcn_global_load_lds((const unsigned*)src, (unsigned __attribute__((address_space(3)))*)lds_dst, 16, 0, 0); }
 template <class Epi>
 PHASE void gemm_phase(const hf* A, int lda, const hf* Bt, int ldb, int M, int N, int K, int group_k, const Epi& epi, char* lds, int bid, int nblk, bool dry) {
   const int ntn = N / G_BN, ntm = M / G_BM, x = bid & 7, nx8 = nblk >> 3;
@@ -258,18 +258,28 @@
       if (kt + 1 < nk) asm volatile("s_waitcnt vmcnt(6) lgkmcnt(0)" ::: "memory"); else asm volatile("s_waitcnt vmcnt(0) lgkmcnt(0)" ::: "memory");
       __builtin_amdgcn_s_barrier();
       asm volatile("" ::: "memory");
-      if (kt + 2 < nk) { const int nb = cur == 0 ? 2 : cur - 1; G_ISSUE(nb, (kt + 2) * G_BK); }
+      const bool pf = (kt + 2 < nk) && !(dry && PROBE_MODE == 2); const int nb = cur == 0 ? 2 : cur - 1; const int pko = (kt + 2) * G_BK;
       const char* Ab = As + cur * LDS_A_BYTES; const char* Bb = Bs + cur * LDS_B_BYTES;
-      if (!(dry && PROBE_MODE == 3))
-#pragma unroll
-      for (int ks = 0; ks < 4; ++ks) {
-        const int ch = ks * 2 + hi;
-        const h8v a0 = *(const h8v*)(Ab + swz(wr * 64 + r32, ch)), a1 = *(const h8v*)(Ab + swz(wr * 64 + 32 + r32, ch));
-        const h8v b0 = *(const h8v*)(Bb + swz(wc * 64 + r32, ch)), b1 = *(const h8v*)(Bb + swz(wc * 64 + 32 + r32, ch));
-        acc[0][0] = __builtin_amdgcn_mfma_f32_32x32x16_f16(b0, a0, acc[0][0], 0, 0, 0);
-        acc[0][1] = __builtin_amdgcn_mfma_f32_32x32x16_f16(b0, a1, acc[0][1], 0, 0, 0);
-        acc[1][0] = __builtin_amdgcn_mfma_f32_32x32x16_f16(b1, a0, acc[1][0], 0, 0, 0);
-        acc[1][1] = __builtin_amdgcn_mfma_f32_32x32x16_f16(b1, a1, acc[1][1], 0, 0, 0);
+      if (!(dry && PROBE_MODE == 3)) {
+        h8v fa[2][2], fb[2][2];
+#define G_FRAG(S, ks_) do { const int ch_ = (ks_) * 2 + hi; fa[S][0] = *(const h8v*)(Ab + swz(wr * 64 + r32, ch_)); fa[S][1] = *(const h8v*)(Ab + swz(wr * 64 + 32 + r32, ch_)); \
+          fb[S][0] = *(const h8v*)(Bb + swz(wc * 64 + r32, ch_)); fb[S][1] = *(const h8v*)(Bb + swz(wc * 64 + 32 + r32, ch_)); } while (0)
+        G_FRAG(0, 0);
+#pragma unroll
+        for (int ks = 0; ks < 4; ++ks) {
+          const int S = ks & 1;
+          if (ks < 3) G_FRAG(S ^ 1, ks + 1);
+          if (pf && ks < 3) {
+            if (ks < 2) { glds16(ag[2 * ks] + pko, adst + nb * LDS_A_BYTES + (2 * ks) * 1024); glds16(ag[2 * ks + 1] + pko, adst + nb * LDS_A_BYTES + (2 * ks + 1) * 1024); }
+            else { glds16(bg[0] + pko, bdst + nb * LDS_B_BYTES); glds16(bg[1] + pko, bdst + nb * LDS_B_BYTES + 1024); }
+          }
+          acc[0][0] = __builtin_amdgcn_mfma_f32_32x32x16_f16(fb[S][0], fa[S][0], acc[0][0], 0, 0, 0);
+          acc[0][1] = __builtin_amdgcn_mfma_f32_32x32x16_f16(fb[S][0], fa[S][1], acc[0][1], 0, 0, 0);
+          acc[1][0] = __builtin_amdgcn_mfma_f32_32x32x16_f16(fb[S][1], fa[S][0], acc[1][0], 0, 0, 0);
+          acc[1][1] = __builtin_amdgcn_mfma_f32_32x32x16_f16(fb[S][1], fa[S][1], acc[1][1], 0, 0, 0);
+          __builtin_amdgcn_sched_barrier(0);
+        }
+#undef G_FRAG
       }
       cur = cur == 2 ? 0 : cur + 1;
     }
@@ -296,14 +306,15 @@
 }
 
 constexpr int SHM_V = 64 * DV * 2, SHM_K = 64 * DK * 2;
-#define KSWZ(row, colB) ((row) * 384 + ((colB) ^ (((row) & 7) << 4)))
+#define KSWZ(row, colB) ((row) * 384 + ((colB) ^ ((((row) >> 1) & 7) << 4)))
 #define SBAR() __builtin_amdgcn_sched_barrier(0)
 constexpr float ATT_SCALE = 0.07216878364870322f;
 constexpr float ATT_THR = 8.f;
 
 DEV unsigned cvtpk(float lo, float hi) { h2v t; t.x = (hf)lo; t.y = (hf)hi; return *(unsigned*)&t; }
 
-DEV void partialSM(f16v& p0, f16v& p1, float& m_reg, float& mn, float& alpha) {
+DEV void partialSM(f16v& p0, f16v& p1, float& m_reg, float& mn, float& alpha, bool dry = false) {
+  if (dry && PROBE_MODE == 5) { mn = m_reg; alpha = 1.f; return; }
   constexpr float C = ATT_SCALE * 1.4426950408889634f;
   float pmax = p0[0];
 #pragma unroll
@@ -322,7 +333,10 @@
 #pragma unroll
   for (int r = 0; r < 16; ++r) p0[r] = __builtin_amdgcn_exp2f(p0[r]);
 }
-DEV void finishSM(f16v& p0, f16v& p1, float alpha, float& l_reg, h8v& pa0, h8v& pa1, h8v& pa2, h8v& pa3) {
+DEV void finishSM(f16v& p0, f16v& p1, float alpha, float& l_reg, h8v& pa0, h8v& pa1, h8v& pa2, h8v& pa3, bool dry = false) {
+  if (dry && PROBE_MODE == 5) { l_reg += p0[0] + p1[0];
+#pragma unroll
+    for (int i = 0; i < 8; ++i) { pa0[i] = (hf)p0[i]; pa1[i] = (hf)p0[8 + i]; pa2[i] = (hf)p1[i]; pa3[i] = (hf)p1[8 + i]; } return; }
 #pragma unroll
   for (int r = 0; r < 16; ++r) p1[r] = __builtin_amdgcn_exp2f(p1[r]);
   float ps = 0.f;
@@ -374,7 +388,7 @@
   pv_one<0>(o[0], vb, pa0, pa1, pa2, pa3); pv_one<1>(o[1], vb, pa0, pa1, pa2, pa3); pv_one<2>(o[2], vb, pa0, pa1, pa2, pa3); pv_one<3>(o[3], vb, pa0, pa1, pa2, pa3);
 }
 
-DEV void attn_body(const hf* __restrict__ Qb, const hf* __restrict__ Kh, const hf* __restrict__ Rh, const hf* __restrict__ Vh, hf* __restrict__ Ob, int seq, char* lds) {
+DEV void attn_body(const hf* __restrict__ Qb, const hf* __restrict__ Kh, const hf* __restrict__ Rh, const hf* __restrict__ Vh, hf* __restrict__ Ob, int seq, char* lds, bool dry) {
   const int tid = get_tid(), wid = tid >> 6, lane = tid & 63, r32 = lane & 31, hi = lane >> 5;
   char* V_lds = lds; char* K_lds = lds + 2 * SHM_V;
   float* wsm = (float*)(lds + 2 * SHM_V + 2 * SHM_K) + wid * 64; float* li_l = wsm; float* al_l = wsm + 32;
@@ -393,38 +407,38 @@
   const int krow = tid >> 3, kch = tid & 7, kst = KSWZ(krow, kch * 16);
   const int vb0 = (int)(uintptr_t)V_lds + v_rd_base(lane);
   const hf* Vg = Vh + (size_t)sr * DV + sc; const hf* Kg = Kh + (size_t)krow * 128 + kch * 8; const hf* Rg = Rh + (size_t)krow * 64 + kch * 8;
-  h8v vs0, vs1, ks0, ks1, ks2;
-#define SLOAD(k0) do { vs0 = *(const h8v*)(Vg + (size_t)(k0) * DV); vs1 = *(const h8v*)(Vg + (size_t)((k0) + 32) * DV); \
+  h8v vs0 = {}, vs1 = {}, ks0 = {}, ks1 = {}, ks2 = {};
+#define SLOAD(k0) do { if (dry && PROBE_MODE == 6) break; vs0 = *(const h8v*)(Vg + (size_t)(k0) * DV); vs1 = *(const h8v*)(Vg + (size_t)((k0) + 32) * DV); \
     ks0 = *(const h8v*)(Kg + (size_t)(k0) * 128); ks1 = *(const h8v*)(Kg + (size_t)(k0) * 128 + 64); ks2 = *(const h8v*)(Rg + (size_t)(k0) * 64); } while (0)
-#define SWRITE(b) do { *(h8v*)(V_lds + (b) * SHM_V + vst0) = vs0; *(h8v*)(V_lds + (b) * SHM_V + vst1) = vs1;          \
+#define SWRITE(b) do { if (dry && PROBE_MODE == 6) break; *(h8v*)(V_lds + (b) * SHM_V + vst0) = vs0; *(h8v*)(V_lds + (b) * SHM_V + vst1) = vs1;          \
     *(h8v*)(K_lds + (b) * SHM_K + kst) = ks0; *(h8v*)(K_lds + (b) * SHM_K + kst + 128) = ks1; *(h8v*)(K_lds + (b) * SHM_K + kst + 256) = ks2; } while (0)
 #define RESC(a) do { if (__any((a) < 1.f)) { if (hi == 0) al_l[r32] = (a); asm volatile("s_waitcnt lgkmcnt(0)" ::: "memory"); \
     _Pragma("unroll") for (int d = 0; d < 4; ++d) _Pragma("unroll") for (int r = 0; r < 16; ++r) o[d][r] *= al_l[crow(r, hi)]; } } while (0)
   f16v pA0, pA1, pB0, pB1; float mnA, mnB, alA, alB; h8v pa0, pa1, pa2, pa3; const int NT = seq / 64;
   SLOAD(0); SWRITE(0); __syncthreads();
-  qkt(pA0, pA1, K_lds, qr, qrl, r32, hi); partialSM(pA0, pA1, m_reg, mnA, alA);
+  qkt(pA0, pA1, K_lds, qr, qrl, r32, hi); partialSM(pA0, pA1, m_reg, mnA, alA, dry);
   SLOAD(64);
   SWRITE(1); __syncthreads();
   for (int j = 1; j + 1 < NT; j += 2) {
     SBAR(); qkt(pB0, pB1, K_lds + SHM_K, qr, qrl, r32, hi);
-    finishSM(pA0, pA1, alA, l_reg, pa0, pa1, pa2, pa3); SBAR();
+    finishSM(pA0, pA1, alA, l_reg, pa0, pa1, pa2, pa3, dry); SBAR();
     SLOAD((j + 1) * 64); SBAR();
-    pv_d0(o, vb0, pa0, pa1, pa2, pa3); partialSM(pB0, pB1, m_reg, mnB, alB);
+    if (!(dry && PROBE_MODE == 4)) pv_d0(o, vb0, pa0, pa1, pa2, pa3); partialSM(pB0, pB1, m_reg, mnB, alB, dry);
     __syncthreads(); SWRITE(0);
     RESC(alB); __syncthreads();
     SBAR(); qkt(pA0, pA1, K_lds, qr, qrl, r32, hi);
-    finishSM(pB0, pB1, alB, l_reg, pa0, pa1, pa2, pa3); SBAR();
+    finishSM(pB0, pB1, alB, l_reg, pa0, pa1, pa2, pa3, dry); SBAR();
     SLOAD((j + 2) * 64); SBAR();
-    pv_d0(o, vb0 + SHM_V, pa0, pa1, pa2, pa3); partialSM(pA0, pA1, m_reg, mnA, alA);
+    if (!(dry && PROBE_MODE == 4)) pv_d0(o, vb0 + SHM_V, pa0, pa1, pa2, pa3); partialSM(pA0, pA1, m_reg, mnA, alA, dry);
     __syncthreads(); SWRITE(1);
     RESC(alA); __syncthreads();
   }
   SBAR(); qkt(pB0, pB1, K_lds + SHM_K, qr, qrl, r32, hi);
-  finishSM(pA0, pA1, alA, l_reg, pa0, pa1, pa2, pa3); SBAR();
-  pv_d0(o, vb0, pa0, pa1, pa2, pa3); partialSM(pB0, pB1, m_reg, mnB, alB);
+  finishSM(pA0, pA1, alA, l_reg, pa0, pa1, pa2, pa3, dry); SBAR();
+  if (!(dry && PROBE_MODE == 4)) pv_d0(o, vb0, pa0, pa1, pa2, pa3); partialSM(pB0, pB1, m_reg, mnB, alB, dry);
   __syncthreads(); RESC(alB);
-  finishSM(pB0, pB1, alB, l_reg, pa0, pa1, pa2, pa3); SBAR();
-  pv_d0(o, vb0 + SHM_V, pa0, pa1, pa2, pa3);
+  finishSM(pB0, pB1, alB, l_reg, pa0, pa1, pa2, pa3, dry); SBAR();
+  if (!(dry && PROBE_MODE == 4)) pv_d0(o, vb0 + SHM_V, pa0, pa1, pa2, pa3);
   if (hi == 0) li_l[r32] = l_reg; asm volatile("s_waitcnt lgkmcnt(0)" ::: "memory");
   float rli[16];
 #pragma unroll
@@ -440,7 +454,108 @@
 #undef RESC
 }
 
-PHASE void attn_phase(PP p, bool with_ctx, char* lds, int bid, int nblk) {
+
+constexpr int AK_SLOT = 24576, AV_SLOT = 16384, A_RING = 3;
+constexpr int A_VOFF = A_RING * AK_SLOT, A_WOFF = A_VOFF + A_RING * AV_SLOT, A_QOFF = A_WOFF + 2048;
+DEV void qkt2(f16v& p0, f16v& p1, const int (&kb)[4], const h8v* qr, const char* qrl) {
+#pragma unroll
+  for (int r = 0; r < 16; ++r) { p0[r] = 0.f; p1[r] = 0.f; }
+  __builtin_amdgcn_s_setprio(1);
+#pragma unroll
+  for (int d0 = 0; d0 < 12; ++d0) {
+    const char* kp = (const char*)(uintptr_t)0;
+    (void)kp;
+    const int a = kb[d0 & 3] + (d0 >> 2) * 8192;
+    const h8v b0 = *reinterpret_cast<const __attribute__((address_space(3))) h8v*>((unsigned)a);
+    const h8v b1 = *reinterpret_cast<const __attribute__((address_space(3))) h8v*>((unsigned)(a + 4096));
+    const h8v q = d0 < 12 - NQL ? qr[d0 < 12 - NQL ? d0 : 0] : *reinterpret_cast<const h8v*>(qrl + (d0 - (12 - NQL)) * 1024);
+    p0 = __builtin_amdgcn_mfma_f32_32x32x16_f16(b0, q, p0, 0, 0, 0);
+    p1 = __builtin_amdgcn_mfma_f32_32x32x16_f16(b1, q, p1, 0, 0, 0);
+  }
+  __builtin_amdgcn_s_setprio(0);
+}
+DEV void attn_body_dma(const hf* __restrict__ Qb, const hf* __restrict__ Kh, const hf* __restrict__ Rh, const hf* __restrict__ Vh, hf* __restrict__ Ob, int seq, char* lds, bool dry) {
+  const int tid = get_tid(), wid = tid >> 6, lane = tid & 63, r32 = lane & 31, hi = lane >> 5;
+  float* wsm = (float*)(lds + A_WOFF) + wid * 64; float* li_l = wsm; float* al_l = wsm + 32;
+  float m_reg = -1e30f, l_reg = 0.f; f16v o[4]; h8v qr[12 - NQL];
+  char* qrl = lds + A_QOFF + wid * (NQL * 1024) + lane * 16;
+#pragma unroll
+  for (int d = 0; d < 4; ++d)
+#pragma unroll
+    for (int r = 0; r < 16; ++r) o[d][r] = 0.f;
+  const hf* Qw = Qb + (size_t)(wid * 32 + r32) * DK + hi * 8;
+#pragma unroll
+  for (int d0 = 0; d0 < 12 - NQL; ++d0) qr[d0] = *(const h8v*)(Qw + d0 * 16);
+#pragma unroll
+  for (int d0 = 12 - NQL; d0 < 12; ++d0) *(h8v*)(qrl + (d0 - (12 - NQL)) * 1024) = *(const h8v*)(Qw + d0 * 16);
+  const hf *sk0, *sk1, *sk2, *sv0, *sv1;
+  { const int row = 8 * wid + (lane >> 3), c = (lane & 7) ^ ((row >> 1) & 7);
+    sk0 = Kh + (size_t)row * 128 + c * 8; sk1 = sk0 + 64; sk2 = Rh + (size_t)row * 64 + c * 8;
+    const int st0 = 4 * wid + (lane >> 5), st1 = st0 + 2;
+    const int kk0 = (st0 >> 2) * 8 + ((lane & 31) >> 2), kk1 = (st1 >> 2) * 8 + ((lane & 31) >> 2);
+    const int k0_ = (kk0 & ~0xC) | ((kk0 & 4) << 1) | ((kk0 & 8) >> 1), k1_ = (kk1 & ~0xC) | ((kk1 & 4) << 1) | ((kk1 & 8) >> 1);
+    sv0 = Vh + (size_t)k0_ * 128 + (st0 & 3) * 32 + (lane & 3) * 8; sv1 = Vh + (size_t)k1_ * 128 + (st1 & 3) * 32 + (lane & 3) * 8; }
+  char* kdst = lds + wid * 1024; char* vdst = lds + A_VOFF + wid * 2048;
+#define A_DMA(slot, t) do { if (dry && PROBE_MODE == 6) break; const size_t ko_ = (size_t)(t) * 64; char* kd_ = kdst + (slot) * AK_SLOT; char* vd_ = vdst + (slot) * AV_SLOT;         \
+    glds16(sk0 + ko_ * 128, kd_); glds16(sk1 + ko_ * 128, kd_ + 8192); glds16(sk2 + ko_ * 64, kd_ + 16384); glds16(sv0 + ko_ * 128, vd_); glds16(sv1 + ko_ * 128, vd_ + 1024); } while (0)
+  int ko4[4];
+#pragma unroll
+  for (int j = 0; j < 4; ++j) ko4[j] = (int)(uintptr_t)lds + r32 * 128 + (((2 * j + hi) ^ ((r32 >> 1) & 7)) << 4);
+  const int vb0 = (int)(uintptr_t)lds + A_VOFF + v_rd_base(lane);
+#define RESC2(a) do { if (__any((a) < 1.f)) { if (hi == 0) al_l[r32] = (a); asm volatile("s_waitcnt lgkmcnt(0)" ::: "memory"); \
+    _Pragma("unroll") for (int d = 0; d < 4; ++d) _Pragma("unroll") for (int r = 0; r < 16; ++r) o[d][r] *= al_l[crow(r, hi)]; } } while (0)
+#define A_KB(slot) do { _Pragma("unroll") for (int j = 0; j < 4; ++j) kb[j] = ko4[j] + (slot) * AK_SLOT; } while (0)
+#define A_NEXT(s_) ((s_) == 2 ? 0 : (s_) + 1)
+  f16v pA0, pA1, pB0, pB1; float mnA, mnB, alA, alB; h8v pa0, pa1, pa2, pa3; const int NT = seq / 64;
+  int kb[4];
+  A_DMA(0, 0); A_DMA(1, 1);
+  __syncthreads();
+  A_KB(0); qkt2(pA0, pA1, kb, qr, qrl); partialSM(pA0, pA1, m_reg, mnA, alA, dry);
+  if (2 < NT) A_DMA(2, 2);
+  int sc = 1;
+  for (int j = 1; j + 1 < NT; j += 2) {
+    { const int sp = sc == 0 ? 2 : sc - 1;
+      SBAR(); A_KB(sc); qkt2(pB0, pB1, kb, qr, qrl);
+      finishSM(pA0, pA1, alA, l_reg, pa0, pa1, pa2, pa3, dry); SBAR();
+      if (!(dry && PROBE_MODE == 4)) pv_d0(o, vb0 + sp * AV_SLOT, pa0, pa1, pa2, pa3);
+      partialSM(pB0, pB1, m_reg, mnB, alB, dry);
+      __syncthreads();
+      if (j + 2 < NT) A_DMA(sp, j + 2);
+      RESC2(alB); sc = A_NEXT(sc); }
+    { const int sp = sc == 0 ? 2 : sc - 1;
+      SBAR(); A_KB(sc); qkt2(pA0, pA1, kb, qr, qrl);
+      finishSM(pB0, pB1, alB, l_reg, pa0, pa1, pa2, pa3, dry); SBAR();
+      if (!(dry && PROBE_MODE == 4)) pv_d0(o, vb0 + sp * AV_SLOT, pa0, pa1, pa2, pa3);
+      partialSM(pA0, pA1, m_reg, mnA, alA, dry);
+      __syncthreads();
+      if (j + 3 < NT) A_DMA(sp, j + 3);
+      RESC2(alA); sc = A_NEXT(sc); }
+  }
+  { const int sp = sc == 0 ? 2 : sc - 1;
+    SBAR(); A_KB(sc); qkt2(pB0, pB1, kb, qr, qrl);
+    finishSM(pA0, pA1, alA, l_reg, pa0, pa1, pa2, pa3, dry); SBAR();
+    if (!(dry && PROBE_MODE == 4)) pv_d0(o, vb0 + sp * AV_SLOT, pa0, pa1, pa2, pa3);
+    partialSM(pB0, pB1, m_reg, mnB, alB, dry);
+    RESC2(alB);
+    finishSM(pB0, pB1, alB, l_reg, pa0, pa1, pa2, pa3, dry); SBAR();
+    if (!(dry && PROBE_MODE == 4)) pv_d0(o, vb0 + sc * AV_SLOT, pa0, pa1, pa2, pa3); }
+  if (hi == 0) li_l[r32] = l_reg; asm volatile("s_waitcnt lgkmcnt(0)" ::: "memory");
+  float rli[16];
+#pragma unroll
+  for (int r = 0; r < 16; ++r) rli[r] = __builtin_amdgcn_rcpf(li_l[crow(r, hi)]);
+  hf* Ow = Ob + (size_t)(wid * 32) * 1024;
+#pragma unroll
+  for (int r = 0; r < 16; ++r) { const int orow = crow(r, hi);
+#pragma unroll
+    for (int d0 = 0; d0 < 4; ++d0) Ow[(size_t)orow * 1024 + d0 * 32 + r32] = (hf)(o[d0][r] * rli[r]); }
+  __syncthreads();
+#undef A_DMA
+#undef RESC2
+#undef A_KB
+#undef A_NEXT
+}
+
+PHASE void attn_phase(PP p, bool with_ctx, char* lds, int bid, int nblk, bool dry) {
   const hf* Q = (const hf*)(p->ws + OFF_Q); const hf* Qc = (const hf*)(p->ws + OFF_QC);
   const hf* Kb = (const hf*)(p->ws + OFF_K); const hf* KR = (const hf*)(p->ws + OFF_KR); const hf* Vb = (const hf*)(p->ws + OFF_V); hf* O = (hf*)(p->ws + OFF_ATT);
   const int nx = NB * NH * (SEQ / 256), nitems = nx + (with_ctx ? NB * NH : 0);
@@ -451,7 +566,8 @@
     const int b = bh >> 3, h = bh & 7, koff = isx ? 0 : SEQ, seq = isx ? TKV : CTXL;
     const hf* Qp = isx ? Q + ((size_t)bh * SEQ + qb * 256) * DK : Qc + (size_t)bh * CTXL * DK;
     const size_t orow = isx ? (size_t)(b * SEQ + qb * 256) : (size_t)(NTOK + b * CTXL);
-    attn_body(Qp, Kb + ((size_t)bh * TKV + koff) * 128, KR + ((size_t)b * TKV + koff) * 64, Vb + ((size_t)bh * TKV + koff) * DV, O + orow * 1024 + h * DV, seq, lds);
+    if (dry) O = (hf*)(p->ws + OFF_PD);
+    attn_body_dma(Qp, Kb + ((size_t)bh * TKV + koff) * 128, KR + ((size_t)b * TKV + koff) * 64, Vb + ((size_t)bh * TKV + koff) * DV, O + orow * 1024 + h * DV, seq, lds, dry);
   }
 }
 
@@ -497,29 +613,43 @@
 #pragma unroll
       for (int i = 0; i < 4; ++i) { v[hh * 8 + i] = ALPHA * x0[i] + gate[c0 + i] * (float)y[i]; v[hh * 8 + 4 + i] = ALPHA * x1[i] + gate[c0 + 4 + i] * (float)y[4 + i]; }
     }
-    float* xo = dry ? (float*)nullptr : (last ? p->out + (size_t)row * 1024 : X + (size_t)row * 1024);
-    hf* ho = (dry || last) ? (hf*)nullptr : H + (size_t)row * 1024;
+    float* xo = dry ? (float*)(p->ws + OFF_PD) + (size_t)row * 1024 : (last ? p->out + (size_t)row * 1024 : X + (size_t)row * 1024);
+    hf* ho = dry ? (hf*)(p->ws + OFF_Z) + (size_t)row * 1024 : (last ? (hf*)nullptr : H + (size_t)row * 1024);
     ln_row(v, lane, lg, lb, xo, ho, scn, shn);
   }
 }
 
 PHASE void pool_phase(PP p, int M, int bid, int nblk) {
   const hf* Z = (const hf*)(p->ws + OFF_Z); hf* P = (hf*)(p->ws + OFF_ATT);
-  const long total = (long)M * 128;
+  const long total = (long)(M / 16) * 128;
   for (long idx = (long)bid * NTHR + get_tid(); idx < total; idx += (long)nblk * NTHR) {
-    const int row = (int)(idx >> 7), ch = (int)(idx & 127), g = ch >> 5, half = 1 << g;
-    int base, L, t;
-    if (row < NTOK) { base = row & ~8191; L = SEQ; t = row & 8191; } else { const int rr = row - NTOK; base = NTOK + (rr & ~255); L = CTXL; t = rr & 255; }
-    const int lo = max(t - half, 0), hi = min(t + half, L);
+    const int run = (int)(idx >> 7), ch = (int)(idx & 127), g = ch >> 5, half = 1 << g;
+    const int row0 = run * 16;
+    int base, L, t0;
+    if (row0 < NTOK) { base = row0 & ~8191; L = SEQ; t0 = row0 & 8191; } else { const int rr = row0 - NTOK; base = NTOK + (rr & ~255); L = CTXL; t0 = rr & 255; }
+    const hf* Zc = Z + (size_t)base * 1024 + ch * 8;
     float s[8] = {0, 0, 0, 0, 0, 0, 0, 0};
-    for (int u = lo; u < hi; ++u) { const h8v z = *(const h8v*)(Z + (size_t)(base + u) * 1024 + ch * 8);
-#pragma unroll
-      for (int i = 0; i < 8; ++i) s[i] += (float)z[i]; }
-    const h8v zs = *(const h8v*)(Z + (size_t)row * 1024 + ch * 8); const float inv = 1.f / (float)(hi - lo);
-    h8v o;
-#pragma unroll
-    for (int i = 0; i < 8; ++i) o[i] = (hf)(s[i] * inv - (float)zs[i]);
-    *(h8v*)(P + (size_t)row * 1024 + ch * 8) = o;
+    { const int lo = max(t0 - half, 0), hi = min(t0 + half, L);
+      for (int u = lo; u < hi; ++u) { const h8v z = *(const h8v*)(Zc + (size_t)u * 1024);
+#pragma unroll
+        for (int i = 0; i < 8; ++i) s[i] += (float)z[i]; } }
+#pragma unroll 4
+    for (int k = 0; k < 16; ++k) {
+      const int t = t0 + k, lo = max(t - half, 0), hi = min(t + half, L);
+      const h8v zs = *(const h8v*)(Zc + (size_t)t * 1024); const float inv = 1.f / (float)(hi - lo);
+      h8v o;
+#pragma unroll
+      for (int i = 0; i < 8; ++i) o[i] = (hf)(s[i] * inv - (float)zs[i]);
+      *(h8v*)(P + (size_t)(base + t) * 1024 + ch * 8) = o;
+      if (k < 15) {
+        if (t + half < L) { const h8v z = *(const h8v*)(Zc + (size_t)(t + half) * 1024);
+#pragma unroll
+          for (int i = 0; i < 8; ++i) s[i] += (float)z[i]; }
+        if (t - half >= 0) { const h8v z = *(const h8v*)(Zc + (size_t)(t - half) * 1024);
+#pragma unroll
+          for (int i = 0; i < 8; ++i) s[i] -= (float)z[i]; }
+      }
+    }
   }
 }
 
@@ -680,13 +810,14 @@
     st[4] = lx; st[5] = nlx > 0u ? nlx : 1u; st[6] = cnt; st[7] = 1u;
   }
   __syncthreads();
-  r.lx = (int)st[4]; r.nlx = (int)st[5]; r.cnt = (int)st[6]; r.rank = (int)st[2];
+  r.lx = __builtin_amdgcn_readfirstlane((int)st[4]); r.nlx = __builtin_amdgcn_readfirstlane((int)st[5]); r.cnt = __builtin_amdgcn_readfirstlane((int)st[6]); r.rank = __builtin_amdgcn_readfirstlane((int)st[2]);
   return r;
 }
 DEV void fp8x16_to_f32(u4v d, float (&o)[16]) {
 #pragma unroll
   for (int q = 0; q < 4; ++q) { const f2v lo = __builtin_amdgcn_cvt_pk_f32_fp8((int)d[q], false), hi = __builtin_amdgcn_cvt_pk_f32_fp8((int)d[q], true); o[4 * q] = lo[0]; o[4 * q + 1] = lo[1]; o[4 * q + 2] = hi[0]; o[4 * q + 3] = hi[1]; }
 }
+DEV void* uniform_ptr(const void* q) { const unsigned long long b = (unsigned long long)q; const unsigned lo = __builtin_amdgcn_readfirstlane((unsigned)b), hi = __builtin_amdgcn_readfirstlane((unsigned)(b >> 32)); return (void*)(((unsigned long long)hi << 32) | lo); }
 template <int CTRL> DEV float dpp_mov(float v) { return __builtin_bit_cast(float, __builtin_amdgcn_update_dpp(0, __builtin_bit_cast(int, v), CTRL, 0xF, 0xF, true)); }
 PHASE void peer_u_phase(PP p, int layer, int M, const XRole r, int bid, int nblk) {
   const int tid = get_tid(), wid = tid >> 6, lane = tid & 63, g = lane >> 3, c = lane & 7;
@@ -694,7 +825,7 @@
   const int t0 = r.rank * 8 + wid, step = r.cnt * 8;
   const int slot_out = g * 16 + ((c & 4) ? 8 : 0) + ((c & 1) ? 4 : 0) + ((c & 2) ? 2 : 0);
   for (int s = r.lx; s < 8; s += r.nlx) {
-    const __amdgpu_buffer_rsrc_t rs = __builtin_amdgcn_make_buffer_rsrc((void*)(p->ws + OFF_U8 + ((size_t)(layer * 8 + s) * NEXP) * 128), 0, NEXP * 128, 0x00020000);
+    const __amdgpu_buffer_rsrc_t rs = __builtin_amdgcn_make_buffer_rsrc(uniform_ptr(p->ws + OFF_U8 + ((size_t)(layer * 8 + s) * NEXP) * 128), 0, NEXP * 128, 0x00020000);
     float* PDs = (float*)(p->ws + OFF_PD) + (size_t)s * MALL * 128 + slot_out;
     const hf* Hs = H + s * 128 + c * 16;
     int eA[16]; u4v dA[16], dB[16]; h8v hA0, hA1, hB0, hB1;
@@ -746,7 +877,7 @@
   const int* IDX = (const int*)(p->ws + OFF_IDX); const float* W = (const float*)(p->ws + OFF_W);
   const int t0 = r.rank * 8 + wid, step = r.cnt * 8;
   for (int s = r.lx; s < 8; s += r.nlx) {
-    const __amdgpu_buffer_rsrc_t rs = __builtin_amdgcn_make_buffer_rsrc((void*)(p->ws + OFF_V8 + ((size_t)(layer * 8 + s) * NEXP) * 128), 0, NEXP * 128, 0x00020000);
+    const __amdgpu_buffer_rsrc_t rs = __builtin_amdgcn_make_buffer_rsrc(uniform_ptr(p->ws + OFF_V8 + ((size_t)(layer * 8 + s) * NEXP) * 128), 0, NEXP * 128, 0x00020000);
     hf* OUTs = (hf*)(p->ws + OFF_Y) + s * 128 + c * 16 + 2 * g;
     int eA[16]; u4v dA[16], dB[16]; float wA[16], wB[16];
 #define V_LOADE(E, tok) do { const i4v* ip_ = (const i4v*)(IDX + (size_t)(tok) * 128 + g * 16); _Pragma("unroll") for (int q = 0; q < 4; ++q) { const i4v t_ = ip_[q]; E[4 * q] = t_[0]; E[4 * q + 1] = t_[1]; E[4 * q + 2] = t_[2]; E[4 * q + 3] = t_[3]; } } while (0)
@@ -838,22 +969,29 @@
   convert_f16(p->in[I_EK2], (hf*)(p->ws + OFF_K2), (long)4 * 8 * 128 * 128 / 8, bid, nblk);
   for (int tb = 0; tb < 2; ++tb) {
     const float* src = p->in[tb ? I_EV : I_EU]; unsigned char* dst = (unsigned char*)(p->ws + (tb ? OFF_V8 : OFF_U8)); float* scl = (float*)(p->ws + (tb ? OFF_SV : OFF_SU));
-    for (int row = bid * 8 + wid; row < 4 * NEXP; row += nblk * 8) {
-      const float* sp = src + (size_t)row * 1024 + lane * 4;
-      f4v a[4]; float mx = 0.f;
-#pragma unroll
-      for (int k = 0; k < 4; ++k) { a[k] = *(const f4v*)(sp + k * 256); mx = fmaxf(mx, fmaxf(fmaxf(fabsf(a[k][0]), fabsf(a[k][1])), fmaxf(fabsf(a[k][2]), fabsf(a[k][3])))); }
-#pragma unroll
-      for (int o = 32; o > 0; o >>= 1) mx = fmaxf(mx, __shfl_xor(mx, o));
-      const float sc = fmaxf(mx, 1e-30f) * (1.f / 448.f), inv = 1.f / sc;
-      const int layer = row >> 14, e = row & (NEXP - 1);
-#pragma unroll
-      for (int k = 0; k < 4; ++k) {
-        int w = __builtin_amdgcn_cvt_pk_fp8_f32(a[k][0] * inv, a[k][1] * inv, 0, false); w = __builtin_amdgcn_cvt_pk_fp8_f32(a[k][2] * inv, a[k][3] * inv, w, true);
-        const int col = k * 256 + lane * 4;
-        *(int*)(dst + ((size_t)(layer * 8 + (col >> 7)) * NEXP + e) * 128 + (col & 127)) = w;
+    for (int row0 = (bid * 8 + wid) * 4; row0 < 4 * NEXP; row0 += nblk * 8 * 4) {
+      f4v a[4][4];
+#pragma unroll
+      for (int rr = 0; rr < 4; ++rr)
+#pragma unroll
+        for (int k = 0; k < 4; ++k) a[rr][k] = __builtin_nontemporal_load((const f4v*)(src + (size_t)(row0 + rr) * 1024 + lane * 4 + k * 256));
+#pragma unroll
+      for (int rr = 0; rr < 4; ++rr) {
+        const int row = row0 + rr; float mx = 0.f;
+#pragma unroll
+        for (int k = 0; k < 4; ++k) mx = fmaxf(mx, fmaxf(fmaxf(fabsf(a[rr][k][0]), fabsf(a[rr][k][1])), fmaxf(fabsf(a[rr][k][2]), fabsf(a[rr][k][3]))));
+#pragma unroll
+        for (int o = 32; o > 0; o >>= 1) mx = fmaxf(mx, __shfl_xor(mx, o));
+        const float sc = fmaxf(mx, 1e-30f) * (1.f / 448.f), inv = 1.f / sc;
+        const int layer = row >> 14, e = row & (NEXP - 1);
+#pragma unroll
+        for (int k = 0; k < 4; ++k) {
+          int w = __builtin_amdgcn_cvt_pk_fp8_f32(a[rr][k][0] * inv, a[rr][k][1] * inv, 0, false); w = __builtin_amdgcn_cvt_pk_fp8_f32(a[rr][k][2] * inv, a[rr][k][3] * inv, w, true);
+          const int col = k * 256 + lane * 4;
+          *(int*)(dst + ((size_t)(layer * 8 + (col >> 7)) * NEXP + e) * 128 + (col & 127)) = w;
+        }
+        if (lane == 0) scl[row] = sc;
       }
-      if (lane == 0) scl[row] = sc;
     }
   }
   {
@@ -910,7 +1048,7 @@
       { EpiKV e{(hf*)(ws + OFF_K), (long)((OFF_V - OFF_K) / 2), (const float*)(ws + OFF_RSSP)};
         gemm_phase<EpiKV>((const hf*)(ws + OFF_Z) + 384, 768, (const hf*)(ws + OFF_WUKV) + (size_t)j * 2048 * 256, 256, MALL, 2048, 256, 0, e, lds, bid, nblk, dry); }
     }
-    else if (sub == 2) attn_phase(p, layer == 0, lds, bid, nblk);
+    else if (sub == 2) attn_phase(p, layer == 0, lds, bid, nblk, dry);
     else { EpiStore e{(hf*)(ws + OFF_Y), 1024, nullptr};
       gemm_phase<EpiStore>((const hf*)(ws + OFF_ATT), 1024, (const hf*)(ws + OFF_WO) + (size_t)j * 1024 * 1024, 1024, M, 1024, 1024, 0, e, lds, bid, nblk, dry); }
   } else {
```

After: 5.024 ms. -8.9%, faster.
